# Kernel tuning notes

Measured on AMD Instinct MI355X. Metric: run time of the kernel, lower is better.

## Reference

```python
import math
import jax
import jax.numpy as jnp
from jax import lax

D_MODEL = 1024
BATCH = 16
SEQ = 4096
DEPTH = 1

GRID_W = 64
CTX_LEN = 256
NORM_EPS = 1e-6

POOL_WINDOWS = (2, 4, 8, 16)
N_POOL_GROUPS = 4
POOL_WIDTH = D_MODEL
POOL_GROUP = POOL_WIDTH // N_POOL_GROUPS

SSD_EXPAND = 2
D_INNER = SSD_EXPAND * D_MODEL
HEAD_DIM = 64
N_HEADS = D_INNER // HEAD_DIM
D_STATE = 128
N_BC_GROUPS = 4
CONV_K = 4
CONV_LEFT = CONV_K // 2
CHUNK = 128
N_DIR = 2
SSD_NORM_GROUPS = N_BC_GROUPS
CONV_DIM = D_INNER + 2 * N_BC_GROUPS * D_STATE

N_BRANCH = 2
OFF_POOL_V = 0
OFF_POOL_Z = OFF_POOL_V + POOL_WIDTH
OFF_SSD_Z = OFF_POOL_Z + POOL_WIDTH
OFF_GATE = OFF_SSD_Z + D_INNER
OFF_XBC = OFF_GATE + N_BRANCH * D_MODEL
OFF_DT = OFF_XBC + CONV_DIM
IN_COLS = OFF_DT + N_DIR * N_HEADS


def rmsnorm(x, w):
    xf = x.astype(jnp.float32)
    y = xf * lax.rsqrt(jnp.mean(xf * xf, axis=-1, keepdims=True) + NORM_EPS)
    return (y * w.astype(jnp.float32)).astype(x.dtype)


def adaln(cond, w_ada, b_ada):
    mod = jax.nn.silu(cond) @ w_ada + b_ada
    return jnp.split(mod, 3, axis=-1)


def centred_dwconv(u, w, b):
    l = u.shape[1]
    up = jnp.pad(u, ((0, 0), (CONV_LEFT, CONV_K - 1 - CONV_LEFT), (0, 0)))
    out = up[:, 0:l] * w[0]
    for k in range(1, CONV_K):
        out = out + up[:, k:k + l] * w[k]
    return out + b


def box_mean(v, k, axis):
    n = v.shape[axis]
    lo, hi = k // 2, k - 1 - k // 2
    cs = jnp.cumsum(v.astype(jnp.float32), axis=axis)
    pad = [(0, 0)] * v.ndim
    pad[axis] = (1, 0)
    cs = jnp.pad(cs, pad)
    t = jnp.arange(n)
    i_hi = jnp.minimum(t + hi + 1, n)
    i_lo = jnp.maximum(t - lo, 0)
    s = jnp.take(cs, i_hi, axis=axis) - jnp.take(cs, i_lo, axis=axis)
    shape = [1] * v.ndim
    shape[axis] = n
    cnt = (i_hi - i_lo).astype(jnp.float32).reshape(shape)
    return (s / cnt).astype(v.dtype)


def pool_mixer(v, pool_w, pool_scale, rows):
    b, l, _ = v.shape
    diffs = []
    for gi, k in enumerate(POOL_WINDOWS):
        vg = v[..., gi * POOL_GROUP:(gi + 1) * POOL_GROUP]
        if rows is None:
            m = box_mean(vg, k, 1)
        else:
            vg2 = vg.reshape(b, rows, GRID_W, POOL_GROUP)
            m = box_mean(box_mean(vg2, k, 1), k, 2).reshape(b, l, POOL_GROUP)
        diffs.append(m - vg)
    d = jnp.stack(diffs, axis=2)
    y = jnp.einsum('blgi,gio->blgo', d, pool_w).reshape(b, l, POOL_WIDTH)
    return y * pool_scale


def ssd_prep(xbc_raw, dt_raw, conv_w, conv_b, dt_bias, a_log):
    b, l, _ = xbc_raw.shape
    xbc = jax.nn.silu(centred_dwconv(xbc_raw, conv_w, conv_b))
    bc = N_BC_GROUPS * D_STATE
    xs = xbc[..., :D_INNER].reshape(b, l, N_HEADS, HEAD_DIM)
    Bm = xbc[..., D_INNER:D_INNER + bc].reshape(b, l, N_BC_GROUPS, D_STATE)
    Cm = xbc[..., D_INNER + bc:].reshape(b, l, N_BC_GROUPS, D_STATE)
    dt = jax.nn.softplus((dt_raw.reshape(b, l, N_DIR, N_HEADS) + dt_bias).astype(jnp.float32))
    A = -jnp.exp(a_log.astype(jnp.float32))
    return xs, Bm, Cm, dt, A


def ssd_scan(xs, dt, A, Bm, Cm, h0, with_output):
    b, l, h, p = xs.shape
    g, n = Bm.shape[2], Bm.shape[3]
    r = h // g
    nc = l // CHUNK
    a_cs = jnp.cumsum((dt * A).reshape(b, nc, CHUNK, g, r), axis=2)
    xdt = (xs * dt[..., None].astype(xs.dtype)).reshape(b, nc, CHUNK, g, r, p)
    Br = Bm.reshape(b, nc, CHUNK, g, n)
    a_last = a_cs[:, :, -1]
    to_end = jnp.exp(a_last[:, :, None] - a_cs).astype(xs.dtype)
    states = jnp.einsum('bcjgn,bcjgrp->bcgrpn', Br, xdt * to_end[..., None])
    chunk_decay = jnp.exp(a_last).astype(xs.dtype)
    if h0 is None:
        h0 = jnp.zeros((b, h, p, n), xs.dtype)

    def step(carry, inp):
        s, d = inp
        nxt = d[..., None, None] * carry + s
        return nxt, (carry if with_output else None)

    h_final, h_start = lax.scan(step, h0.reshape(b, g, r, p, n),
                                (jnp.moveaxis(states, 1, 0), jnp.moveaxis(chunk_decay, 1, 0)))
    h_final = h_final.reshape(b, h, p, n)
    if not with_output:
        return None, h_final
    h_start = jnp.moveaxis(h_start, 0, 1)
    Cr = Cm.reshape(b, nc, CHUNK, g, n)
    seg = a_cs[:, :, :, None] - a_cs[:, :, None]
    lower = jnp.tril(jnp.ones((CHUNK, CHUNK), dtype=bool))[:, :, None, None]
    L = jnp.exp(jnp.where(lower, seg, -jnp.inf)).astype(xs.dtype)
    cb = jnp.einsum('bcign,bcjgn->bcijg', Cr, Br)
    y_diag = jnp.einsum('bcijgr,bcjgrp->bcigrp', cb[..., None] * L, xdt)
    y_off = jnp.einsum('bcign,bcgrpn->bcigrp', Cr, h_start) * jnp.exp(a_cs).astype(xs.dtype)[..., None]
    return (y_diag + y_off).reshape(b, l, h, p), h_final


def bidir_ssd(xs, dt, A, Bm, Cm, h0_f, h0_b, with_output):
    fl = lambda t: jnp.flip(t, axis=1)
    y_f, st_f = ssd_scan(xs, dt[:, :, 0], A[0], Bm, Cm, h0_f, with_output)
    y_b, st_b = ssd_scan(fl(xs), fl(dt[:, :, 1]), A[1], fl(Bm), fl(Cm), h0_b, with_output)
    y = (y_f + fl(y_b)) if with_output else None
    return y, st_f, st_b


def gated_group_rmsnorm(y, z, w):
    b, l, d = y.shape
    u = (y * jax.nn.silu(z)).astype(jnp.float32).reshape(b, l, SSD_NORM_GROUPS, d // SSD_NORM_GROUPS)
    u = u * lax.rsqrt(jnp.mean(u * u, axis=-1, keepdims=True) + NORM_EPS)
    return (u.reshape(b, l, d) * w.astype(jnp.float32)).astype(y.dtype)


def mixer(h, w_in, b_merge, pool_w, pool_scale, conv_w, conv_b, dt_bias, a_log, d_skip, ssd_norm,
          w_proj_pool, w_proj_ssd, w_out, h0_f, h0_b, rows):
    b, l, _ = h.shape
    proj = h @ w_in
    v = proj[..., OFF_POOL_V:OFF_POOL_Z]
    z_pool = proj[..., OFF_POOL_Z:OFF_SSD_Z]
    z_ssd = proj[..., OFF_SSD_Z:OFF_GATE]
    gates = jax.nn.sigmoid(proj[..., OFF_GATE:OFF_XBC] + b_merge)
    xbc_raw = proj[..., OFF_XBC:OFF_DT]
    dt_raw = proj[..., OFF_DT:]
    y_pool = pool_mixer(v, pool_w, pool_scale, rows) * jax.nn.silu(z_pool)
    xs, Bm, Cm, dt, A = ssd_prep(xbc_raw, dt_raw, conv_w, conv_b, dt_bias, a_log)
    y_ssd, st_f, st_b = bidir_ssd(xs, dt, A, Bm, Cm, h0_f, h0_b, True)
    y_ssd = (y_ssd + d_skip[:, None] * xs).reshape(b, l, D_INNER)
    y_ssd = gated_group_rmsnorm(y_ssd, z_ssd, ssd_norm)
    merged = gates[..., :D_MODEL] * (y_pool @ w_proj_pool) + gates[..., D_MODEL:] * (y_ssd @ w_proj_ssd)
    return merged @ w_out, st_f, st_b


def context_states(hc, w_in, conv_w, conv_b, dt_bias, a_log):
    proj = hc @ w_in[:, OFF_XBC:]
    xs, Bm, Cm, dt, A = ssd_prep(proj[..., :CONV_DIM], proj[..., CONV_DIM:], conv_w, conv_b, dt_bias, a_log)
    _, st_f, st_b = bidir_ssd(xs, dt, A, Bm, Cm, None, None, False)
    return st_f, st_b


def _normal(key, shape, scale):
    return jax.random.normal(key, shape, jnp.float32) * scale


def setup_inputs(seed: int = 0) -> dict:
    key = jax.random.key(seed)
    ks = jax.random.split(key, 24)
    D = D_MODEL
    dt0 = jnp.exp(jax.random.uniform(ks[12], (DEPTH, N_DIR, N_HEADS), jnp.float32,
                                     minval=math.log(1e-3), maxval=math.log(1e-1)))
    return {
        'x': _normal(ks[0], (BATCH, SEQ, D), 1.0),
        'c': _normal(ks[1], (BATCH, D), 1.0),
        'ctx': _normal(ks[2], (BATCH, CTX_LEN, D), 1.0),
        'c_ctx': _normal(ks[3], (D,), 1.0),
        'w_ada': _normal(ks[4], (DEPTH, D, 3 * D), 0.5 * D ** -0.5),
        'b_ada': _normal(ks[5], (DEPTH, 3 * D), 0.02),
        'norm_pre': 1.0 + _normal(ks[6], (DEPTH, D), 0.05),
        'norm_post': 1.0 + _normal(ks[7], (DEPTH, D), 0.05),
        'w_in': _normal(ks[8], (DEPTH, D, IN_COLS), D ** -0.5),
        'b_merge': _normal(ks[9], (DEPTH, N_BRANCH * D), 0.02),
        'pool_w': _normal(ks[10], (DEPTH, N_POOL_GROUPS, POOL_GROUP, POOL_GROUP), POOL_GROUP ** -0.5),
        'pool_scale': 1.0 + _normal(ks[11], (DEPTH, POOL_WIDTH), 0.05),
        'conv_w': _normal(ks[13], (DEPTH, CONV_K, CONV_DIM), CONV_K ** -0.5),
        'conv_b': _normal(ks[14], (DEPTH, CONV_DIM), 0.02),
        'dt_bias': dt0 + jnp.log(-jnp.expm1(-dt0)),
        'a_log': jnp.log(jax.random.uniform(ks[15], (DEPTH, N_DIR, N_HEADS), jnp.float32, minval=1.0, maxval=16.0)),
        'd_skip': 1.0 + _normal(ks[16], (DEPTH, N_HEADS), 0.05),
        'ssd_norm': 1.0 + _normal(ks[17], (DEPTH, D_INNER), 0.05),
        'w_proj_pool': _normal(ks[18], (DEPTH, POOL_WIDTH, D), POOL_WIDTH ** -0.5),
        'w_proj_ssd': _normal(ks[19], (DEPTH, D_INNER, D), D_INNER ** -0.5),
        'w_out': _normal(ks[20], (DEPTH, D, D), D ** -0.5),
    }


def reference(x, c, ctx, c_ctx, w_ada, b_ada, norm_pre, norm_post, w_in, b_merge, pool_w, pool_scale,
              conv_w, conv_b, dt_bias, a_log, d_skip, ssd_norm, w_proj_pool, w_proj_ssd, w_out):
    rows = x.shape[1] // GRID_W
    for layer in range(DEPTH):
        shift, scale, gate = adaln(c[:, None, :], w_ada[layer], b_ada[layer])
        shift_c, scale_c, gate_c = adaln(c_ctx, w_ada[layer], b_ada[layer])
        hc = rmsnorm(ctx, norm_pre[layer]) * (1.0 + scale_c) + shift_c
        if layer + 1 < DEPTH:
            out_c, st_f, st_b = mixer(hc, w_in[layer], b_merge[layer], pool_w[layer], pool_scale[layer],
                                      conv_w[layer], conv_b[layer], dt_bias[layer], a_log[layer],
                                      d_skip[layer], ssd_norm[layer], w_proj_pool[layer],
                                      w_proj_ssd[layer], w_out[layer], None, None, None)
            ctx_next = ctx + gate_c * rmsnorm(out_c, norm_post[layer])
        else:
            st_f, st_b = context_states(hc, w_in[layer], conv_w[layer], conv_b[layer],
                                        dt_bias[layer], a_log[layer])
            ctx_next = ctx
        hx = rmsnorm(x, norm_pre[layer]) * (1.0 + scale) + shift
        out_x, _, _ = mixer(hx, w_in[layer], b_merge[layer], pool_w[layer], pool_scale[layer],
                            conv_w[layer], conv_b[layer], dt_bias[layer], a_log[layer],
                            d_skip[layer], ssd_norm[layer], w_proj_pool[layer],
                            w_proj_ssd[layer], w_out[layer], st_f, st_b, rows)
        x = x + gate * rmsnorm(out_x, norm_post[layer])
        ctx = ctx_next
    return x
```

## Files before the change

kernel.hip:

```cpp
#include <hip/hip_runtime.h>
#include <hip/hip_cooperative_groups.h>
#include <cstdio>
#include <cstdint>
namespace cg = cooperative_groups;
namespace pg8 {
#define PG8_LAS __attribute__((address_space(3)))
typedef unsigned short bf16_t;
typedef short bf16x8 __attribute__((ext_vector_type(8)));
typedef float f32x4 __attribute__((ext_vector_type(4)));
typedef unsigned u32x4 __attribute__((ext_vector_type(4)));
constexpr int BM = 256, BK = 64, HALF = 128, HTB = HALF * BK * 2  , STAGE_BYTES = 8 * HTB, NXCD = 8, WGM = 8;

__host__ __device__ __forceinline__ int lds_byte(int r, int c) { const int st = (r >> 4) * 2 + (c >> 5), rr = r & 15, cc = c & 31, ob = rr * 64 + cc * 2; return st * 1024 + (ob ^ (((ob >> 9) & 1) << 5)); }
__host__ __device__ __forceinline__ void stage_rc(int b, int& R, int& C) { const int st = b / 1024, sb = b % 1024, swz = sb ^ (((sb >> 9) & 1) << 5); R = (st >> 1) * 16 + swz / 64; C = (st & 1) * 32 + (swz % 64) / 2; }
__host__ __device__ __forceinline__ int perm32(int rho) { const int n = rho >> 4, i = rho & 15; return 8 * (i >> 2) + 4 * n + (i & 3); }

struct Unit { int pm, pn; };
struct Gemm { const bf16_t* A; const bf16_t* Bt; int lda, ldb, K, a_pn_off; };
struct StaticOrder {
    int nM, nN, nwg, G, c;
    __host__ __device__ void init(int M, int N, int G_, int c_) { nM = M / BM; nN = N / BM; nwg = nM * nN; G = G_; c = c_; }
    __host__ __device__ bool next(int i, Unit& u) const {
        const long L = (long)i * G + c; if (L >= nwg) return false;
        int wgid = (int)L; { const int q = nwg / NXCD, r = nwg % NXCD, xcd = wgid % NXCD, off = wgid / NXCD; wgid = (xcd < r ? xcd * (q + 1) : r * (q + 1) + (xcd - r) * q) + off; }
        const int nig = WGM * nN, gid = wgid / nig, fm = gid * WGM, gsz = (nM - fm) < WGM ? (nM - fm) : WGM;
        u.pm = fm + ((wgid % nig) % gsz); u.pn = (wgid % nig) / gsz; return true;
    }
    __device__ __forceinline__ void a_ready(const Unit&) const {}
    __device__ __forceinline__ void done(const Unit&) const {}
};
typedef float f32x2_cv __attribute__((ext_vector_type(2)));
typedef __bf16 bf16x2_cv __attribute__((ext_vector_type(2)));
__device__ __forceinline__ unsigned cvt_pk_bf16(float lo, float hi) { const f32x2_cv v = {lo, hi}; const bf16x2_cv b = __builtin_convertvector(v, bf16x2_cv); return __builtin_bit_cast(unsigned, b); }
template <class Epi, class Sched, bool ALIGN_EPI = false, bool SP2 = false>
__device__ __forceinline__ void gemm_phase(PG8_LAS unsigned char* lds, const Gemm g, const Sched& S, const Epi& E, int tid_in) {
    int tid_l = tid_in; asm volatile("" : "+v"(tid_l));
    const int tid = tid_l, wid = __builtin_amdgcn_readfirstlane(tid >> 6), lane = tid & 63, wr = wid >> 2, wc = wid & 3, fr = lane & 15, fq = lane >> 4;
    const int K = g.K, nt = K / BK;
    unsigned voffA[2], voffB[2];
#pragma unroll
    for (int i = 0; i < 2; ++i) { int R, C; stage_rc(tid * 16 + i * 8192, R, C); const int Rb = Epi::PERM ? ((R & ~31) + perm32(R & 31)) : R;
        voffA[i] = (unsigned)(R * g.lda + C) * 2u; voffB[i] = (unsigned)(Rb * g.ldb + C) * 2u; }
    const size_t kstep = (size_t)(BK * 2);
    const size_t hstepA = (size_t)HALF * g.lda * 2, hstepB = (size_t)HALF * g.ldb * 2;
    const size_t tstepA = 2 * hstepA, tstepB = 2 * hstepB, pnoffA = (size_t)g.a_pn_off * 2;
    const unsigned ldsw = (unsigned)wid * 1024u;
    const int aoff = lds_byte(wr * 64 + fr, fq * 8), boff = lds_byte(wc * 32 + fr, fq * 8);
#define PG8_SA(b, h) (((b) * 2 + (h)) * HTB)
#define PG8_SB(b, h) ((4 + (b) * 2 + (h)) * HTB)
#define PG8_STAGE(bufoff, gbase, voff) do { _Pragma("unroll") for (int _i = 0; _i < 2; ++_i) \
        __builtin_amdgcn_global_load_lds((const unsigned*)((const char*)(gbase) + (voff)[_i]), (PG8_LAS unsigned*)(lds + (bufoff) + ldsw + _i * 8192), 16, 0, 0); } while (0)
#define PG8_LDA(dst, b, h) do { _Pragma("unroll") for (int m = 0; m < 4; ++m) _Pragma("unroll") for (int k = 0; k < 2; ++k) dst[m][k] = *(const PG8_LAS bf16x8*)(lds + PG8_SA(b, h) + aoff + m * 2048 + k * 1024); } while (0)
#define PG8_LDB(dst, b, h) do { _Pragma("unroll") for (int n = 0; n < 2; ++n) _Pragma("unroll") for (int k = 0; k < 2; ++k) dst[n][k] = *(const PG8_LAS bf16x8*)(lds + PG8_SB(b, h) + boff + n * 2048 + k * 1024); } while (0)
#define PG8_MMA(ai, bj, At, Bt) do { __builtin_amdgcn_s_setprio(1); _Pragma("unroll") for (int m = 0; m < 4; ++m) _Pragma("unroll") for (int n = 0; n < 2; ++n) _Pragma("unroll") for (int k = 0; k < 2; ++k) \
        acc[ai][bj][m][n] = __builtin_amdgcn_mfma_f32_16x16x32_bf16(Bt[n][k], At[m][k], acc[ai][bj][m][n], 0, 0, 0); __builtin_amdgcn_s_setprio(0); } while (0)
#define PG8_WAIT_V(n) asm volatile("s_waitcnt vmcnt(" #n ")" ::: "memory")
#define PG8_WAIT_L(n) asm volatile("s_waitcnt lgkmcnt(" #n ")" ::: "memory")
#define PG8_BAR __builtin_amdgcn_s_barrier()
#define PG8_SCHED __builtin_amdgcn_sched_barrier(0)
    Unit cur, nxt; int ui = 0;
    if (!S.next(0, cur)) return;
    f32x4 acc[2][2][4][2];
#pragma unroll
    for (int a = 0; a < 2; ++a)
#pragma unroll
        for (int b = 0; b < 2; ++b)
#pragma unroll
            for (int m = 0; m < 4; ++m)
#pragma unroll
                for (int n = 0; n < 2; ++n) acc[a][b][m][n] = (f32x4){0.f, 0.f, 0.f, 0.f};
    bf16x8 At[4][2], B0[2][2], B1[2][2];
    const char* cA = (const char*)g.A + (size_t)cur.pm * tstepA + (size_t)cur.pn * pnoffA; const char* cB = (const char*)g.Bt + (size_t)cur.pn * tstepB;
    S.a_ready(cur);
    if constexpr (SP2) {
        PG8_STAGE(PG8_SB(0, 0), cB, voffB); PG8_STAGE(PG8_SB(0, 1), cB + hstepB, voffB); PG8_STAGE(PG8_SA(0, 0), cA, voffA); PG8_STAGE(PG8_SA(0, 1), cA + hstepA, voffA);
        if (wr == 1) PG8_BAR;
        PG8_WAIT_V(2); PG8_BAR;
        PG8_STAGE(PG8_SB(1, 0), cB + kstep, voffB); PG8_STAGE(PG8_SA(1, 0), cA + kstep, voffA); PG8_STAGE(PG8_SB(1, 1), cB + hstepB + kstep, voffB);
        PG8_WAIT_V(6); PG8_BAR;
    } else {
        PG8_STAGE(PG8_SB(0, 0), cB, voffB); PG8_STAGE(PG8_SA(0, 0), cA, voffA); PG8_STAGE(PG8_SB(0, 1), cB + hstepB, voffB); PG8_STAGE(PG8_SA(0, 1), cA + hstepA, voffA);
        if (wr == 1) PG8_BAR;
        PG8_WAIT_V(4); PG8_BAR;
        PG8_STAGE(PG8_SB(1, 0), cB + kstep, voffB); PG8_STAGE(PG8_SA(1, 0), cA + kstep, voffA); PG8_STAGE(PG8_SB(1, 1), cB + hstepB + kstep, voffB);
        PG8_WAIT_V(6); PG8_BAR;
    }
    for (;;) {
        const bool has_next = S.next(ui + 1, nxt);
        const char* nA = has_next ? (const char*)g.A + (size_t)nxt.pm * tstepA + (size_t)nxt.pn * pnoffA : cA; const char* nB = has_next ? (const char*)g.Bt + (size_t)nxt.pn * tstepB : cB;
        for (int t = 0; t < nt; t += 2) {
            const bool last = (t == nt - 2);
            const char* a1 = cA + (size_t)(t + 1) * kstep;
            const char* a2 = last ? nA : cA + (size_t)(t + 2) * kstep; const char* b2 = last ? nB : cB + (size_t)(t + 2) * kstep;
            const char* a3 = a2 + kstep; const char* b3 = b2 + kstep;
            if (last && has_next) S.a_ready(nxt);
            if constexpr (SP2) {
            PG8_LDB(B0, 0, 0); PG8_LDB(B1, 0, 1); PG8_SCHED; PG8_LDA(At, 0, 0); PG8_STAGE(PG8_SA(1, 1), a1 + hstepA, voffA);
            PG8_WAIT_V(8); PG8_WAIT_L(0); PG8_BAR; PG8_MMA(0, 0, At, B0); PG8_MMA(0, 1, At, B1); PG8_BAR; PG8_SCHED;
            PG8_LDA(At, 0, 1); PG8_STAGE(PG8_SB(0, 0), b2, voffB); PG8_STAGE(PG8_SB(0, 1), b2 + hstepB, voffB); PG8_STAGE(PG8_SA(0, 0), a2, voffA);
            PG8_WAIT_V(8); PG8_WAIT_L(0); PG8_BAR; PG8_MMA(1, 0, At, B0); PG8_MMA(1, 1, At, B1); PG8_BAR; PG8_SCHED;
            PG8_LDB(B0, 1, 0); PG8_LDB(B1, 1, 1); PG8_SCHED; PG8_LDA(At, 1, 0); PG8_STAGE(PG8_SA(0, 1), a2 + hstepA, voffA);
            PG8_WAIT_V(8); PG8_WAIT_L(0); PG8_BAR; PG8_MMA(0, 0, At, B0); PG8_MMA(0, 1, At, B1); PG8_BAR; PG8_SCHED;
            PG8_LDA(At, 1, 1); PG8_STAGE(PG8_SB(1, 0), b3, voffB); PG8_STAGE(PG8_SB(1, 1), b3 + hstepB, voffB); PG8_STAGE(PG8_SA(1, 0), a3, voffA);
            PG8_WAIT_V(8); PG8_WAIT_L(0); PG8_BAR; PG8_MMA(1, 0, At, B0); PG8_MMA(1, 1, At, B1); PG8_BAR; PG8_SCHED;
            } else {
            PG8_LDB(B0, 0, 0); PG8_SCHED; PG8_LDA(At, 0, 0); PG8_STAGE(PG8_SA(1, 1), a1 + hstepA, voffA);
            PG8_WAIT_L(8); PG8_BAR; PG8_WAIT_L(0); PG8_MMA(0, 0, At, B0); PG8_BAR; PG8_SCHED;
            PG8_LDB(B1, 0, 1); PG8_STAGE(PG8_SB(0, 0), b2, voffB);
            PG8_BAR; PG8_WAIT_L(0); PG8_MMA(0, 1, At, B1); PG8_BAR;
            PG8_LDA(At, 0, 1); PG8_STAGE(PG8_SA(0, 0), a2, voffA);
            PG8_BAR; PG8_WAIT_L(0); PG8_MMA(1, 0, At, B0); PG8_BAR; PG8_SCHED;
            PG8_STAGE(PG8_SB(0, 1), b2 + hstepB, voffB);
            PG8_WAIT_V(6); PG8_BAR; PG8_MMA(1, 1, At, B1); PG8_BAR;
            PG8_LDB(B0, 1, 0); PG8_SCHED; PG8_LDA(At, 1, 0); PG8_STAGE(PG8_SA(0, 1), a2 + hstepA, voffA);
            PG8_WAIT_L(8); PG8_BAR; PG8_WAIT_L(0); PG8_MMA(0, 0, At, B0); PG8_BAR; PG8_SCHED;
            PG8_LDB(B1, 1, 1); PG8_STAGE(PG8_SB(1, 0), b3, voffB);
            PG8_BAR; PG8_WAIT_L(0); PG8_MMA(0, 1, At, B1); PG8_BAR;
            PG8_LDA(At, 1, 1); PG8_STAGE(PG8_SA(1, 0), a3, voffA);
            PG8_BAR; PG8_WAIT_L(0); PG8_MMA(1, 0, At, B0); PG8_BAR; PG8_SCHED;
            PG8_STAGE(PG8_SB(1, 1), b3 + hstepB, voffB);
            PG8_WAIT_V(6); PG8_BAR; PG8_MMA(1, 1, At, B1); PG8_BAR;
            }
        }
        if constexpr (ALIGN_EPI) { if (wr == 0) PG8_BAR; }
        if constexpr (!Epi::AFTER_DRAIN) { E(acc, cur, wr, wc, fr, fq); S.done(cur); }
        if (!has_next) break;
#pragma unroll
        for (int a = 0; a < 2; ++a)
#pragma unroll
            for (int b = 0; b < 2; ++b)
#pragma unroll
                for (int m = 0; m < 4; ++m)
#pragma unroll
                    for (int n = 0; n < 2; ++n) acc[a][b][m][n] = (f32x4){0.f, 0.f, 0.f, 0.f};
        cur = nxt; cA = nA; cB = nB; ++ui;
        if constexpr (ALIGN_EPI) { if (wr == 1) PG8_BAR; }
    }
    PG8_WAIT_V(0);
    if constexpr (!ALIGN_EPI) { if (wr == 0) PG8_BAR; }
    PG8_BAR;
    if constexpr (Epi::AFTER_DRAIN) { E.fused(acc, cur, wr, wc, fr, fq, lds, wid, lane); S.done(cur); }
#undef PG8_SA
#undef PG8_SB
#undef PG8_STAGE
#undef PG8_LDA
#undef PG8_LDB
#undef PG8_MMA
#undef PG8_WAIT_V
#undef PG8_WAIT_L
#undef PG8_BAR
#undef PG8_SCHED
}
}
using pg8::bf16_t; using pg8::bf16x8; using pg8::f32x4; using pg8::u32x4; using pg8::cvt_pk_bf16;
#define LAS __attribute__((address_space(3)))
typedef unsigned u32x2 __attribute__((ext_vector_type(2)));
#define DI __device__ __forceinline__

constexpr int D = 1024, BATCH = 16, SEQ = 4096, CTXL = 256, NH = 32;
constexpr int INP = 9472;
constexpr int NB = 8, T = NB * SEQ, NGRP = BATCH / NB, CT = BATCH * CTXL;
constexpr float EPS = 1e-6f;
constexpr int NTHR = 512;
constexpr int LDS_BYTES = 147456;

constexpr size_t MiB = 1u << 20;
constexpr size_t al256(size_t x) { return (x + 255) & ~(size_t)255; }
constexpr size_t WS_WIN = 0;
constexpr size_t WS_WPP = WS_WIN + al256((size_t)INP * 1024 * 2);
constexpr size_t WS_WPS = WS_WPP + 2 * MiB;
constexpr size_t WS_WO = WS_WPS + 4 * MiB;
constexpr size_t WS_PW = WS_WO + 2 * MiB;
constexpr size_t WS_MOD = WS_PW + MiB / 2;
constexpr size_t WS_HC = WS_MOD + al256(17 * 3072 * 4);
constexpr size_t WS_CXBC = WS_HC + (size_t)CT * 1024 * 2;
constexpr size_t WS_CDT = WS_CXBC + (size_t)CT * 3072 * 2;
constexpr size_t WS_CXT = WS_CDT + (size_t)CT * 64 * 4;
constexpr size_t WS_CBT = WS_CXT + (size_t)CT * 2048 * 2;
constexpr size_t WS_CDTV = WS_CBT + (size_t)CT * 512 * 2;
constexpr size_t WS_CACS = WS_CDTV + (size_t)2 * CT * 32 * 4;
constexpr size_t WS_HX = WS_CACS + (size_t)2 * CT * 32 * 4;
constexpr size_t WS_V = WS_HX + (size_t)T * 1024 * 2;
constexpr size_t WS_SZS = WS_V + (size_t)T * 1024 * 2;
constexpr size_t WS_GATES = WS_SZS + (size_t)T * 2048 * 2;
constexpr size_t WS_XBC = WS_GATES + (size_t)T * 2048 * 2;
constexpr size_t WS_DTR = WS_XBC + (size_t)T * 3072 * 2;
constexpr size_t WS_XT = WS_DTR + (size_t)T * 64 * 4;
constexpr size_t WS_CG = WS_XT + (size_t)T * 2048 * 2;
constexpr size_t WS_BT = WS_CG + (size_t)T * 512 * 2;
constexpr size_t WS_GT = WS_BT + (size_t)T * 512 * 2;
constexpr size_t WS_DTV = WS_GT + (size_t)T * 512 * 2;
constexpr size_t WS_ACS = WS_DTV + (size_t)2 * T * 32 * 4;
constexpr size_t WS_END = WS_ACS + (size_t)2 * T * 32 * 4;
constexpr size_t WS_BAR = al256(WS_END);
constexpr size_t WS_YF = WS_XBC, WS_YP = WS_XBC + (size_t)T * 2048 * 2, WS_YB = WS_HX, WS_MRG = WS_HX;
static_assert(WS_BAR + 16384 <= 1024 * MiB, "workspace map");

DI float bflo(unsigned w) { return __uint_as_float(w << 16); }
DI float bfhi(unsigned w) { return __uint_as_float(w & 0xffff0000u); }
DI float silu_f(float x) { return x * __builtin_amdgcn_rcpf(1.f + __expf(-x)); }
DI float sigm_f(float x) { return __builtin_amdgcn_rcpf(1.f + __expf(-x)); }
DI float wave_sum(float v, int lane) {
#pragma unroll
    for (int o = 1; o < 64; o <<= 1) v += __int_as_float(__builtin_amdgcn_ds_bpermute((lane ^ o) << 2, __float_as_int(v)));
    return v;
}
DI u32x4 pack8(const float* o) { u32x4 w; w.x = cvt_pk_bf16(o[0], o[1]); w.y = cvt_pk_bf16(o[2], o[3]); w.z = cvt_pk_bf16(o[4], o[5]); w.w = cvt_pk_bf16(o[6], o[7]); return w; }
DI void unpack8(u32x4 w, float* o) { o[0] = bflo(w.x); o[1] = bfhi(w.x); o[2] = bflo(w.y); o[3] = bfhi(w.y); o[4] = bflo(w.z); o[5] = bfhi(w.z); o[6] = bflo(w.w); o[7] = bfhi(w.w); }
#define MFMA16(a, b, c) __builtin_amdgcn_mfma_f32_16x16x32_bf16((a), (b), (c), 0, 0, 0)

DI int fresh_lane() { unsigned m = ~0u; asm volatile("" : "+s"(m)); int l = (int)__builtin_amdgcn_mbcnt_hi(m, __builtin_amdgcn_mbcnt_lo(m, 0u)); asm volatile("" : "+v"(l)); return l; }
struct EpiInProj {
    static constexpr bool PERM = true, AFTER_DRAIN = false;
    bf16_t *V, *SZP, *SZS, *GATES, *XBC; float* DT; const float* b_merge; int pn_base;
    __device__ __forceinline__ void operator()(const f32x4 (&acc)[2][2][4][2], const pg8::Unit& u, int wr, int wc, int, int) const { const int ln_ = fresh_lane(), fr = ln_ & 15, fq = ln_ >> 4;
        const int pn = u.pn + pn_base; int mode, ldc, colt; bf16_t* O;
        if (pn < 4) { mode = 0; O = V; ldc = 1024; colt = pn * 256; }
        else if (pn < 8) { mode = 1; O = SZP; ldc = 1024; colt = (pn - 4) * 256; }
        else if (pn < 16) { mode = 1; O = SZS; ldc = 2048; colt = (pn - 8) * 256; }
        else if (pn < 24) { mode = 2; O = GATES; ldc = 2048; colt = (pn - 16) * 256; }
        else if (pn < 36) { mode = 0; O = XBC; ldc = 3072; colt = (pn - 24) * 256; }
        else { mode = 3; O = nullptr; ldc = 64; colt = 0; }
        const int row0 = u.pm * 256 + wr * 64 + fr;
        if (mode == 3) {
            if (wc < 2) {
#pragma unroll
                for (int ai = 0; ai < 2; ++ai)
#pragma unroll
                    for (int m = 0; m < 4; ++m) { float* rp = DT + (size_t)(row0 + ai * 128 + m * 16) * 64 + wc * 32 + 8 * fq;
                        *(f32x4*)rp = acc[ai][0][m][0]; *(f32x4*)(rp + 4) = acc[ai][0][m][1]; }
            }
            return;
        }
        const int col0 = colt + wc * 32 + 8 * fq;
#define INPROJ_WALK(...) \
        _Pragma("unroll") for (int ai = 0; ai < 2; ++ai) _Pragma("unroll") for (int m = 0; m < 4; ++m) { bf16_t* rowp = O + (size_t)(row0 + ai * 128 + m * 16) * ldc + col0; \
            _Pragma("unroll") for (int bj = 0; bj < 2; ++bj) { f32x4 v0 = acc[ai][bj][m][0], v1 = acc[ai][bj][m][1]; __VA_ARGS__ \
                u32x4 w; w.x = cvt_pk_bf16(v0[0], v0[1]); w.y = cvt_pk_bf16(v0[2], v0[3]); w.z = cvt_pk_bf16(v1[0], v1[1]); w.w = cvt_pk_bf16(v1[2], v1[3]); \
                *(u32x4*)(rowp + bj * 128) = w; } asm volatile("" ::: "memory"); }
        if (mode == 0) { INPROJ_WALK() }
        else if (mode == 1) { INPROJ_WALK(_Pragma("unroll") for (int e = 0; e < 4; ++e) { v0[e] = silu_f(v0[e]); v1[e] = silu_f(v1[e]); }) }
        else { INPROJ_WALK({ const f32x4 b0 = *(const f32x4*)(b_merge + col0 + bj * 128), b1 = *(const f32x4*)(b_merge + col0 + bj * 128 + 4);
                 _Pragma("unroll") for (int e = 0; e < 4; ++e) { v0[e] = sigm_f(v0[e] + b0[e]); v1[e] = sigm_f(v1[e] + b1[e]); } }) }
#undef INPROJ_WALK
    }
};
#define EPI_WALK(...) \
    const int row0_ = u.pm * 256 + wr * 64 + fr, col0_ = u.pn * 256 + wc * 32 + 8 * fq; \
    _Pragma("unroll") for (int ai = 0; ai < 2; ++ai) _Pragma("unroll") for (int m = 0; m < 4; ++m) { const size_t row = (size_t)(row0_ + ai * 128 + m * 16); \
    _Pragma("unroll") for (int bj = 0; bj < 2; ++bj) { const int col = col0_ + bj * 128; const f32x4 v0 = acc[ai][bj][m][0], v1 = acc[ai][bj][m][1]; __VA_ARGS__ } asm volatile("" ::: "memory"); }

struct EpiPool {
    static constexpr bool PERM = true, AFTER_DRAIN = false;
    bf16_t* YP; const bf16_t* SZP; const float* pscale;
    __device__ __forceinline__ void operator()(const f32x4 (&acc)[2][2][4][2], const pg8::Unit& u, int wr, int wc, int, int) const { const int ln_ = fresh_lane(), fr = ln_ & 15, fq = ln_ >> 4;
        EPI_WALK({ const f32x4 s0 = *(const f32x4*)(pscale + col), s1 = *(const f32x4*)(pscale + col + 4); float z[8]; unpack8(*(const u32x4*)(SZP + row * 1024 + col), z);
            float o[8]; o[0] = v0[0] * s0[0] * z[0]; o[1] = v0[1] * s0[1] * z[1]; o[2] = v0[2] * s0[2] * z[2]; o[3] = v0[3] * s0[3] * z[3];
            o[4] = v1[0] * s1[0] * z[4]; o[5] = v1[1] * s1[1] * z[5]; o[6] = v1[2] * s1[2] * z[6]; o[7] = v1[3] * s1[3] * z[7];
            *(u32x4*)(YP + row * 1024 + col) = pack8(o); })
    }
};
struct EpiM1 {
    static constexpr bool PERM = true, AFTER_DRAIN = false;
    float* TMP; const bf16_t* GATES;
    __device__ __forceinline__ void operator()(const f32x4 (&acc)[2][2][4][2], const pg8::Unit& u, int wr, int wc, int, int) const { const int ln_ = fresh_lane(), fr = ln_ & 15, fq = ln_ >> 4;
        EPI_WALK({ float gt[8]; unpack8(*(const u32x4*)(GATES + row * 2048 + col), gt);
            f32x4 o0, o1; o0[0] = v0[0] * gt[0]; o0[1] = v0[1] * gt[1]; o0[2] = v0[2] * gt[2]; o0[3] = v0[3] * gt[3]; o1[0] = v1[0] * gt[4]; o1[1] = v1[1] * gt[5]; o1[2] = v1[2] * gt[6]; o1[3] = v1[3] * gt[7];
            *(f32x4*)(TMP + row * 1024 + col) = o0; *(f32x4*)(TMP + row * 1024 + col + 4) = o1; })
    }
};
struct EpiM2 {
    static constexpr bool PERM = true, AFTER_DRAIN = false;
    const float* TMP; const bf16_t* GATES; bf16_t* MRG;
    __device__ __forceinline__ void operator()(const f32x4 (&acc)[2][2][4][2], const pg8::Unit& u, int wr, int wc, int, int) const { const int ln_ = fresh_lane(), fr = ln_ & 15, fq = ln_ >> 4;
        EPI_WALK({ float gt[8]; unpack8(*(const u32x4*)(GATES + row * 2048 + 1024 + col), gt);
            const f32x4 t0 = *(const f32x4*)(TMP + row * 1024 + col), t1 = *(const f32x4*)(TMP + row * 1024 + col + 4);
            float o[8]; o[0] = t0[0] + v0[0] * gt[0]; o[1] = t0[1] + v0[1] * gt[1]; o[2] = t0[2] + v0[2] * gt[2]; o[3] = t0[3] + v0[3] * gt[3];
            o[4] = t1[0] + v1[0] * gt[4]; o[5] = t1[1] + v1[1] * gt[5]; o[6] = t1[2] + v1[2] * gt[6]; o[7] = t1[3] + v1[3] * gt[7];
            *(u32x4*)(MRG + row * 1024 + col) = pack8(o); })
    }
};
struct EpiF32 {
    static constexpr bool PERM = true, AFTER_DRAIN = false;
    float* O;
    __device__ __forceinline__ void operator()(const f32x4 (&acc)[2][2][4][2], const pg8::Unit& u, int wr, int wc, int, int) const { const int ln_ = fresh_lane(), fr = ln_ & 15, fq = ln_ >> 4;
        EPI_WALK({ *(f32x4*)(O + row * 1024 + col) = v0; *(f32x4*)(O + row * 1024 + col + 4) = v1; })
    }
};
DI void transpose_item(const float* W, int K, int N, bf16_t* WT, int ldo, int row_off, LAS float* scr, int item, int lane) {
    const int nblk = N / 32, kb = item / nblk, nb = item % nblk, k0 = 64 * kb, n0 = 32 * nb;
#pragma unroll 8
    for (int i = 0; i < 32; ++i) { const int kk = 2 * i + (lane >> 5); scr[kk * 33 + (lane & 31)] = W[(size_t)(k0 + kk) * N + n0 + (lane & 31)]; }
    asm volatile("s_waitcnt lgkmcnt(0)" ::: "memory");
    const int c = lane & 7;
#pragma unroll
    for (int j = 0; j < 4; ++j) { const int n = (lane >> 3) + 8 * j; const LAS float* s = scr + (8 * c) * 33 + n;
        u32x4 o; o.x = cvt_pk_bf16(s[0 * 33], s[1 * 33]); o.y = cvt_pk_bf16(s[2 * 33], s[3 * 33]); o.z = cvt_pk_bf16(s[4 * 33], s[5 * 33]); o.w = cvt_pk_bf16(s[6 * 33], s[7 * 33]);
        *(u32x4*)(WT + (size_t)(row_off + n0 + n) * ldo + k0 + 8 * c) = o; }
    asm volatile("s_waitcnt lgkmcnt(0)" ::: "memory");
}
DI void mod_item(LAS unsigned char* lds, const float* c, const float* c_ctx, const float* w_ada, const float* b_ada, float* MOD, int item, int tid) {
    LAS float* sS = (LAS float*)lds;
    LAS float* sP = (LAS float*)(lds + 17 * 1024 * 4);
    for (int i = tid; i < 17 * 1024; i += NTHR) { const float v = i < 16 * 1024 ? c[i] : c_ctx[i - 16 * 1024]; sS[i] = silu_f(v); }
    __syncthreads();
    const int col = tid & 63, kseg = tid >> 6, n = item * 64 + col;
    float acc[17];
#pragma unroll
    for (int r = 0; r < 17; ++r) acc[r] = 0.f;
    for (int k = kseg * 128; k < kseg * 128 + 128; ++k) { const float w = w_ada[(size_t)k * 3072 + n];
#pragma unroll
        for (int r = 0; r < 17; ++r) acc[r] += sS[r * 1024 + k] * w; }
#pragma unroll
    for (int r = 0; r < 17; ++r) sP[(kseg * 17 + r) * 64 + col] = acc[r];
    __syncthreads();
    for (int i = tid; i < 17 * 64; i += NTHR) { const int r = i >> 6, cc = i & 63; float s = b_ada[item * 64 + cc];
#pragma unroll
        for (int q = 0; q < 8; ++q) s += sP[(q * 17 + r) * 64 + cc];
        MOD[r * 3072 + item * 64 + cc] = s; }
    __syncthreads();
}
DI void modnorm_row(const float* xrow, const float* npre, const float* mod, bf16_t* orow, int lane) {
    f32x4 v[4]; float ss = 0.f;
#pragma unroll
    for (int j = 0; j < 4; ++j) { v[j] = *(const f32x4*)(xrow + 4 * lane + 256 * j); ss += (v[j].x * v[j].x + v[j].y * v[j].y) + (v[j].z * v[j].z + v[j].w * v[j].w); }
    const float rstd = rsqrtf(wave_sum(ss, lane) * (1.f / 1024.f) + EPS);
#pragma unroll
    for (int j = 0; j < 4; ++j) { const int c0 = 4 * lane + 256 * j; const f32x4 w = *(const f32x4*)(npre + c0), sh = *(const f32x4*)(mod + c0), sc = *(const f32x4*)(mod + 1024 + c0);
        f32x4 o;
#pragma unroll
        for (int e = 0; e < 4; ++e) o[e] = v[j][e] * rstd * w[e] * (1.f + sc[e]) + sh[e];
        u32x2 p; p.x = cvt_pk_bf16(o[0], o[1]); p.y = cvt_pk_bf16(o[2], o[3]); *(u32x2*)(orow + c0) = p; }
}
DI void final_row(float* yrow, const float* xrow, const float* npost, const float* gate, int lane) {
    f32x4 v[4]; float ss = 0.f;
#pragma unroll
    for (int j = 0; j < 4; ++j) { v[j] = *(const f32x4*)(yrow + 4 * lane + 256 * j); ss += (v[j].x * v[j].x + v[j].y * v[j].y) + (v[j].z * v[j].z + v[j].w * v[j].w); }
    const float rstd = rsqrtf(wave_sum(ss, lane) * (1.f / 1024.f) + EPS);
#pragma unroll
    for (int j = 0; j < 4; ++j) { const int c0 = 4 * lane + 256 * j; const f32x4 w = *(const f32x4*)(npost + c0), g = *(const f32x4*)(gate + c0), x = *(const f32x4*)(xrow + c0);
        f32x4 o;
#pragma unroll
        for (int e = 0; e < 4; ++e) o[e] = x[e] + g[e] * (v[j][e] * rstd * w[e]);
        *(f32x4*)(yrow + c0) = o; }
}
DI void gnorm_item(bf16_t* yf, const bf16_t* yb, const bf16_t* szs, const float* w, int lane) {
    float a[8], b[8], z[8], u[8]; unpack8(*(const u32x4*)(yf + lane * 8), a); unpack8(*(const u32x4*)(yb + lane * 8), b); unpack8(*(const u32x4*)(szs + lane * 8), z);
    float ss = 0.f;
#pragma unroll
    for (int e = 0; e < 8; ++e) { u[e] = (a[e] + b[e]) * z[e]; ss += u[e] * u[e]; }
    const float r = rsqrtf(wave_sum(ss, lane) * (1.f / 512.f) + EPS);
    const f32x4 w0 = *(const f32x4*)(w + lane * 8), w1 = *(const f32x4*)(w + lane * 8 + 4);
    float o[8];
#pragma unroll
    for (int e = 0; e < 4; ++e) { o[e] = u[e] * r * w0[e]; o[4 + e] = u[4 + e] * r * w1[e]; }
    *(u32x4*)(yf + lane * 8) = pack8(o);
}

constexpr int RS = 272;
DI void conv_xs_wave(LAS unsigned char* wl, const bf16_t* src, int L, int c, int hb, bf16_t* dst_tile, const float* conv_w, const float* conv_b, int lane) {
    const int cp = lane & 31, th = lane >> 5, ch = hb * 64 + 2 * cp;
    float w0[4], w1[4];
#pragma unroll
    for (int k = 0; k < 4; ++k) { w0[k] = conv_w[k * 3072 + ch]; w1[k] = conv_w[k * 3072 + ch + 1]; }
    const float b0 = conv_b[ch], b1 = conv_b[ch + 1];
    const int t0 = c * 128 + th * 64 - 2;
    unsigned raw[67];
#pragma unroll
    for (int r = 0; r < 67; ++r) { const int t = t0 + r; raw[r] = 0u; if (t >= 0 && t < L) raw[r] = *(const unsigned*)(src + (size_t)t * 3072 + ch); }
#pragma unroll
    for (int blk = 0; blk < 8; ++blk) { float o0[8], o1[8];
#pragma unroll
        for (int u = 0; u < 8; ++u) { float s0 = b0, s1 = b1;
#pragma unroll
            for (int k = 0; k < 4; ++k) { s0 += w0[k] * bflo(raw[blk * 8 + u + k]); s1 += w1[k] * bfhi(raw[blk * 8 + u + k]); }
            o0[u] = silu_f(s0); o1[u] = silu_f(s1); }
        *(LAS u32x4*)(wl + (2 * cp) * RS + (th * 64 + blk * 8) * 2) = pack8(o0);
        *(LAS u32x4*)(wl + (2 * cp + 1) * RS + (th * 64 + blk * 8) * 2) = pack8(o1); }
    asm volatile("s_waitcnt lgkmcnt(0)" ::: "memory");
#pragma unroll
    for (int q = 0; q < 16; ++q) { const int row = q * 4 + (lane >> 4), cb = (lane & 15) * 16;
        *(u32x4*)((char*)dst_tile + row * 256 + cb) = *(const LAS u32x4*)(wl + row * RS + cb); }
    asm volatile("s_waitcnt lgkmcnt(0)" ::: "memory");
}
DI void conv_bc_item(LAS unsigned char* lds, const bf16_t* src, int L, int c, int g, bf16_t* bt_tile, bf16_t* cg_rows, bf16_t* gt_tile, const float* conv_w, const float* conv_b, int tid) {
    LAS unsigned char* sB = lds; LAS unsigned char* sC = lds + 128 * RS;
    {
        const int p_ = tid & 127, tq = tid >> 7, mat = p_ >> 6, n2 = 2 * (p_ & 63), ch = 2048 + mat * 512 + g * 128 + n2;
        LAS unsigned char* sM = mat ? sC : sB;
        float w0[4], w1[4];
#pragma unroll
        for (int k = 0; k < 4; ++k) { w0[k] = conv_w[k * 3072 + ch]; w1[k] = conv_w[k * 3072 + ch + 1]; }
        const float b0 = conv_b[ch], b1 = conv_b[ch + 1];
        unsigned raw[4][11];
#pragma unroll
        for (int ps = 0; ps < 4; ++ps)
#pragma unroll
            for (int r = 0; r < 11; ++r) { const int t = c * 128 + (ps * 4 + tq) * 8 - 2 + r; raw[ps][r] = 0u; if (t >= 0 && t < L) raw[ps][r] = *(const unsigned*)(src + (size_t)t * 3072 + ch); }
#pragma unroll
        for (int ps = 0; ps < 4; ++ps) { const int tk0 = (ps * 4 + tq) * 8; float o0[8], o1[8];
#pragma unroll
            for (int u = 0; u < 8; ++u) { float s0 = b0, s1 = b1;
#pragma unroll
                for (int k = 0; k < 4; ++k) { s0 += w0[k] * bflo(raw[ps][u + k]); s1 += w1[k] * bfhi(raw[ps][u + k]); }
                o0[u] = silu_f(s0); o1[u] = silu_f(s1);
                *(LAS unsigned*)(sM + (tk0 + u) * RS + n2 * 2) = cvt_pk_bf16(o0[u], o1[u]); }
            if (mat == 0) { *(u32x4*)(bt_tile + (size_t)n2 * 128 + tk0) = pack8(o0); *(u32x4*)(bt_tile + (size_t)(n2 + 1) * 128 + tk0) = pack8(o1); } }
    }
    __syncthreads();
    if (cg_rows) { const int row = tid >> 2, cb = (tid & 3) * 64;
#pragma unroll
        for (int q = 0; q < 4; ++q) *(u32x4*)((char*)(cg_rows + (size_t)row * 512) + cb + q * 16) = *(const LAS u32x4*)(sC + row * RS + cb + q * 16); }
    if (gt_tile) { const int wid = tid >> 6, lane = tid & 63, fr = lane & 15, fq = lane >> 4;
        f32x4 acc[8];
#pragma unroll
        for (int jb = 0; jb < 8; ++jb) acc[jb] = (f32x4){0.f, 0.f, 0.f, 0.f};
#pragma unroll
        for (int ks = 0; ks < 4; ++ks) { const bf16x8 cf = *(const LAS bf16x8*)(sC + (16 * wid + fr) * RS + (ks * 32 + fq * 8) * 2);
#pragma unroll
            for (int jb = 0; jb < 8; ++jb) { const bf16x8 bfr = *(const LAS bf16x8*)(sB + (jb * 16 + fr) * RS + (ks * 32 + fq * 8) * 2); acc[jb] = MFMA16(bfr, cf, acc[jb]); } }
#pragma unroll
        for (int jb = 0; jb < 8; ++jb) { u32x2 p; p.x = cvt_pk_bf16(acc[jb][0], acc[jb][1]); p.y = cvt_pk_bf16(acc[jb][2], acc[jb][3]);
            *(u32x2*)(gt_tile + (size_t)(16 * wid + fr) * 128 + jb * 16 + fq * 4) = p; } }
    __syncthreads();
}
DI void dt_item(LAS unsigned char* lds, const float* dtr, int L, int c, float* dtv, float* acs, size_t dir_stride, const float* dt_bias, const float* a_log, int tid) {
    LAS float* sTot = (LAS float*)lds;
    const int col = tid & 63, seg = tid >> 6, dir = col >> 5, h = col & 31;
    const float bias = dt_bias[col], A = -__expf(a_log[col]);
    float dtl[16], cs[16];
#pragma unroll
    for (int u = 0; u < 16; ++u) { const float x = dtr[(size_t)(c * 128 + seg * 16 + u) * 64 + col] + bias; dtl[u] = x > 20.f ? x : log1pf(expf(x)); }
    float run = 0.f;
    if (dir == 0) {
#pragma unroll
        for (int u = 0; u < 16; ++u) { run += dtl[u] * A; cs[u] = run; }
    } else {
#pragma unroll
        for (int u = 15; u >= 0; --u) { run += dtl[u] * A; cs[u] = run; }
    }
    sTot[seg * 64 + col] = run;
    __syncthreads();
    float off = 0.f;
#pragma unroll
    for (int s = 0; s < 8; ++s) { const float v = sTot[s * 64 + col]; if (dir == 0 ? (s < seg) : (s > seg)) off += v; }
    const size_t o = (size_t)dir * dir_stride + (size_t)h * L + c * 128 + seg * 16;
#pragma unroll
    for (int q = 0; q < 4; ++q) { *(f32x4*)(dtv + o + 4 * q) = (f32x4){dtl[4 * q], dtl[4 * q + 1], dtl[4 * q + 2], dtl[4 * q + 3]};
        *(f32x4*)(acs + o + 4 * q) = (f32x4){cs[4 * q] + off, cs[4 * q + 1] + off, cs[4 * q + 2] + off, cs[4 * q + 3] + off}; }
    __syncthreads();
}
DI void pool_wave(LAS unsigned char* wl, const bf16_t* v, bf16_t* dd, int r, int gi, int cq, int lane) {
    LAS float* sV = (LAS float*)wl;
    const int k = 2 << gi, lo = k >> 1, hi = k - 1 - lo;
    const int c8 = lane & 7, wq = lane >> 3, ch = gi * 256 + cq * 64 + c8 * 8;
    const int r_lo = max(r - lo, 0), r_hi = min(r + hi + 1, 64);
    const float inv_r = 1.f / (float)(r_hi - r_lo);
    float acc[8][8]; u32x4 ctr[8];
#pragma unroll
    for (int q = 0; q < 8; ++q) { ctr[q] = (u32x4){0u, 0u, 0u, 0u};
#pragma unroll
        for (int e = 0; e < 8; ++e) acc[q][e] = 0.f; }
    for (int rr = r_lo; rr < r_hi; ++rr) { u32x4 x[8];
#pragma unroll
        for (int q = 0; q < 8; ++q) x[q] = *(const u32x4*)(v + ((size_t)(rr * 64 + wq * 8 + q) * 1024 + ch));
#pragma unroll
        for (int q = 0; q < 8; ++q) { float f[8]; unpack8(x[q], f);
#pragma unroll
            for (int e = 0; e < 8; ++e) acc[q][e] += f[e];
            if (rr == r) ctr[q] = x[q]; } }
#pragma unroll
    for (int q = 0; q < 8; ++q) { LAS float* p = sV + (wq * 8 + q) * 68 + c8 * 8;
        *(LAS f32x4*)p = (f32x4){acc[q][0] * inv_r, acc[q][1] * inv_r, acc[q][2] * inv_r, acc[q][3] * inv_r};
        *(LAS f32x4*)(p + 4) = (f32x4){acc[q][4] * inv_r, acc[q][5] * inv_r, acc[q][6] * inv_r, acc[q][7] * inv_r}; }
    asm volatile("s_waitcnt lgkmcnt(0)" ::: "memory");
    const int wb = wq * 8;
    f32x4 s0 = (f32x4){0.f, 0.f, 0.f, 0.f}, s1 = s0;
    for (int ww = max(wb - lo, 0); ww < min(wb + hi + 1, 64); ++ww) { const LAS float* p = sV + ww * 68 + c8 * 8; s0 += *(const LAS f32x4*)p; s1 += *(const LAS f32x4*)(p + 4); }
#pragma unroll
    for (int q = 0; q < 8; ++q) { const int w = wb + q, w_lo = max(w - lo, 0), w_hi = min(w + hi + 1, 64);
        const float inv_w = 1.f / (float)(w_hi - w_lo); float cv[8]; unpack8(ctr[q], cv); float o[8];
#pragma unroll
        for (int e = 0; e < 4; ++e) { o[e] = s0[e] * inv_w - cv[e]; o[4 + e] = s1[e] * inv_w - cv[4 + e]; }
        *(u32x4*)(dd + ((size_t)(r * 64 + w) * 1024 + ch)) = pack8(o);
        if (q < 7) { const int wa = w + 1 + hi, ws_ = w - lo;
            if (wa < 64) { const LAS float* p = sV + wa * 68 + c8 * 8; s0 += *(const LAS f32x4*)p; s1 += *(const LAS f32x4*)(p + 4); }
            if (ws_ >= 0) { const LAS float* p = sV + ws_ * 68 + c8 * 8; s0 -= *(const LAS f32x4*)p; s1 -= *(const LAS f32x4*)(p + 4); } } }
    asm volatile("s_waitcnt lgkmcnt(0)" ::: "memory");
}
DI void ssd_phase(LAS unsigned char* lds, const unsigned char* ws, const float* d_skip_p, int b0, int vcu, int G, int tid_in) {
    int tid_l = tid_in; asm volatile("" : "+v"(tid_l));
    const int tid = tid_l, wid = __builtin_amdgcn_readfirstlane(tid >> 6), lane = tid & 63, fr = lane & 15, fq = lane >> 4;
    constexpr int TILE = 64 * RS, OFF_HB = 2 * TILE, OFF_SC = 4 * TILE;
    const unsigned lb = (unsigned)(size_t)lds;
    unsigned a_frag = lb + fr * RS + fq * 16, a_f = lb + OFF_SC + fq * 32, a_xw = lb + (tid >> 3) * RS + (tid & 7) * 32, a_hw = lb + OFF_HB + fr * RS + wid * 32 + fq * 8, a_sw = lb + OFF_SC + tid * 4,
             a_ai = lb + OFF_SC + 512 + (wid * 16 + fr) * 4;
    asm volatile("" : "+v"(a_frag), "+v"(a_f), "+v"(a_xw), "+v"(a_hw), "+v"(a_sw), "+v"(a_ai));
    unsigned ln_bt = (wid * 16 + fr) * 256 + fq * 16, ln_cg = (wid * 16 + fr) * 1024 + fq * 16, ln_xt = tid * 32, ln_da = tid * 4, ln_y = (wid * 16 + fr) * 4096 + fq * 8;
    asm volatile("" : "+v"(ln_bt), "+v"(ln_cg), "+v"(ln_xt), "+v"(ln_da), "+v"(ln_y));
#define XTF(q, pb, ks) (*(const LAS bf16x8*)(a_frag + ((q) * TILE + (pb) * 16 * RS + (ks) * 64)))
#define HBF(q, pb, ks) (*(const LAS bf16x8*)(a_frag + (OFF_HB + (q) * TILE + (pb) * 16 * RS + (ks) * 64)))
#define SCV(q, arr, ks, half) (*(const LAS f32x4*)(a_f + ((q) * 1536 + (arr) * 512 + (ks) * 128 + (half) * 16)))
    for (int pair = vcu; pair < NB * 32; pair += G) {
        const int hh = pair & 7, g = (pair >> 3) & 3, bl = pair >> 5, h = g * 8 + hh, bg = b0 + bl;
        const float dsk = d_skip_p[h];
        f32x4 accH[2][4];
        u32x4 xt0[2], xt1[2]; bf16x8 bt[2][4], gt[2][4], cgf[2][4]; float r_dt[2], r_acs[2], r_alast[2];
#pragma unroll
        for (int q = 0; q < 2; ++q) { xt0[q] = (u32x4){0u, 0u, 0u, 0u}; xt1[q] = xt0[q]; r_dt[q] = 0.f; r_acs[q] = 0.f; r_alast[q] = 0.f;
#pragma unroll
            for (int k = 0; k < 4; ++k) { accH[q][k] = (f32x4){0.f, 0.f, 0.f, 0.f}; bt[q][k] = (bf16x8){0, 0, 0, 0, 0, 0, 0, 0}; gt[q][k] = bt[q][k]; cgf[q][k] = bt[q][k]; } }
#define UNI(v_) asm volatile("" : "+s"(v_))
#define SSD_LOAD_XT_DA(q, s_) do { const int s__ = (s_); unsigned xo, dof, aof; \
        if (s__ < 2) { const int cc = q == 0 ? s__ : 1 - s__; xo = (unsigned)WS_CXT + (unsigned)((bg * 2 + cc) * 2048 + h * 64) * 256u; const unsigned o = ((unsigned)((q * 16 + bg) * 32 + h) * 256u + cc * 128) * 4u; dof = (unsigned)WS_CDTV + o; aof = (unsigned)WS_CACS + o; } \
        else { const int c_ = q == 0 ? s__ - 2 : 33 - s__; xo = (unsigned)WS_XT + (unsigned)((bl * 32 + c_) * 2048 + h * 64) * 256u; const unsigned o = ((unsigned)((q * NB + bl) * 32 + h) * 4096u + c_ * 128) * 4u; dof = (unsigned)WS_DTV + o; aof = (unsigned)WS_ACS + o; } \
        UNI(xo); UNI(dof); UNI(aof); const unsigned char* xp = ws + xo; const unsigned char* dp = ws + dof; const unsigned char* ap = ws + aof; \
        xt0[q] = *(const u32x4*)(xp + ln_xt); xt1[q] = *(const u32x4*)(xp + ln_xt + 16); \
        if (tid < 128) { r_dt[q] = *(const float*)(dp + ln_da); r_acs[q] = *(const float*)(ap + ln_da); } r_alast[q] = *(const float*)(ap + (q == 0 ? 127 * 4 : 0)); } while (0)
#define SSD_LOAD_BT(q, s_) do { const int s__ = (s_); unsigned bo; \
        if (s__ < 2) { const int cc = q == 0 ? s__ : 1 - s__; bo = (unsigned)WS_CBT + (unsigned)((bg * 2 + cc) * 512 + g * 128) * 256u; } \
        else { const int c_ = q == 0 ? s__ - 2 : 33 - s__; bo = (unsigned)WS_BT + (unsigned)((bl * 32 + c_) * 512 + g * 128) * 256u; } \
        UNI(bo); const unsigned char* bp = ws + bo; \
        _Pragma("unroll") for (int ks = 0; ks < 4; ++ks) bt[q][ks] = *(const bf16x8*)(bp + ln_bt + ks * 64); } while (0)
#define SSD_LOAD_GT_CG(q, s_) do { const int c_ = q == 0 ? (s_) - 2 : 33 - (s_); \
        unsigned go = (unsigned)WS_GT + (unsigned)(((bl * 32 + c_) * 4 + g) * 128) * 256u, co = (unsigned)WS_CG + (unsigned)(bl * 4096 + c_ * 128) * 1024u + g * 256; \
        UNI(go); UNI(co); const unsigned char* gp = ws + go; const unsigned char* cp_ = ws + co; \
        _Pragma("unroll") for (int ks = 0; ks < 4; ++ks) { gt[q][ks] = *(const bf16x8*)(gp + ln_bt + ks * 64); cgf[q][ks] = *(const bf16x8*)(cp_ + ln_cg + ks * 64); } } while (0)
        SSD_LOAD_XT_DA(0, 0); SSD_LOAD_XT_DA(1, 0); SSD_LOAD_BT(0, 0); SSD_LOAD_BT(1, 0);
        for (int s = 0; s < 34; ++s) {
            float alast[2];
#pragma unroll
            for (int q = 0; q < 2; ++q) {
                *(LAS u32x4*)(a_xw + q * TILE) = xt0[q]; *(LAS u32x4*)(a_xw + (q * TILE + 16)) = xt1[q];
#pragma unroll
                for (int pb = 0; pb < 4; ++pb) { u32x2 pk; pk.x = cvt_pk_bf16(accH[q][pb][0], accH[q][pb][1]); pk.y = cvt_pk_bf16(accH[q][pb][2], accH[q][pb][3]);
                    *(LAS u32x2*)(a_hw + (q * TILE + pb * 16 * RS)) = pk; }
                alast[q] = r_alast[q];
                if (tid < 128) { *(LAS float*)(a_sw + q * 1536) = r_dt[q]; *(LAS float*)(a_sw + (q * 1536 + 512)) = r_acs[q]; *(LAS float*)(a_sw + (q * 1536 + 1024)) = r_dt[q] * __expf(alast[q] - r_acs[q]); }
            }
            __syncthreads();
            if (s + 1 < 34) { SSD_LOAD_XT_DA(0, s + 1); SSD_LOAD_XT_DA(1, s + 1); }
            if (s >= 2) {
#pragma unroll
              for (int q = 0; q < 2; ++q) {
                const int c_ = q == 0 ? s - 2 : 33 - s;
                f32x4 accD[4];
#pragma unroll
                for (int pb = 0; pb < 4; ++pb) accD[pb] = (f32x4){0.f, 0.f, 0.f, 0.f};
                int i_l = wid * 16 + fr; asm volatile("" : "+v"(i_l)); const int i = i_l;
                const float acs_i = *(const LAS float*)(a_ai + q * 1536);
                const float ei = __expf(acs_i);
#pragma unroll
                for (int ks = 0; ks < 4; ++ks) { float cv[8]; unpack8(__builtin_bit_cast(u32x4, cgf[q][ks]), cv);
#pragma unroll
                    for (int e = 0; e < 8; ++e) cv[e] *= ei;
                    const bf16x8 cs = __builtin_bit_cast(bf16x8, pack8(cv));
#pragma unroll
                    for (int pb = 0; pb < 4; ++pb) { const bf16x8 a = HBF(q, pb, ks); accD[pb] = MFMA16(a, cs, accD[pb]); } }
#pragma unroll
                for (int ks = 0; ks < 4; ++ks) {
                    const bool need = q == 0 ? (ks <= (wid >> 1)) : (ks >= (wid >> 1));
                    if (need) {
                        const int j0 = ks * 32 + fq * 8;
                        const f32x4 a0 = SCV(q, 1, ks, 0), a1 = SCV(q, 1, ks, 1), d0 = SCV(q, 0, ks, 0), d1 = SCV(q, 0, ks, 1);
                        float gv[8]; unpack8(__builtin_bit_cast(u32x4, gt[q][ks]), gv); float mv[8];
#pragma unroll
                        for (int e = 0; e < 8; ++e) { const int j = j0 + e; const float aj = e < 4 ? a0[e & 3] : a1[e & 3], dj = e < 4 ? d0[e & 3] : d1[e & 3];
                            const bool valid = q == 0 ? (j <= i) : (j >= i);
                            float val = gv[e] * __expf(acs_i - aj) * dj; if (q == 0 && j == i) val += dsk;
                            mv[e] = valid ? val : 0.f; }
                        const bf16x8 mf = __builtin_bit_cast(bf16x8, pack8(mv));
#pragma unroll
                        for (int pb = 0; pb < 4; ++pb) { const bf16x8 a = XTF(q, pb, ks); accD[pb] = MFMA16(a, mf, accD[pb]); }
                    }
                }
                unsigned yo = (unsigned)(q == 0 ? WS_YF : WS_YB) + ((unsigned)(bl * 4096 + c_ * 128) * 2048u + h * 64) * 2u; UNI(yo);
                unsigned char* yrow = (unsigned char*)ws + yo + ln_y;
#pragma unroll
                for (int pb = 0; pb < 4; ++pb) { u32x2 pk; pk.x = cvt_pk_bf16(accD[pb][0], accD[pb][1]); pk.y = cvt_pk_bf16(accD[pb][2], accD[pb][3]);
                    *(u32x2*)(yrow + pb * 32) = pk; }
                if (s + 1 < 34) SSD_LOAD_GT_CG(q, s + 1);
              }
            } else if (s + 1 >= 2) { SSD_LOAD_GT_CG(0, s + 1); SSD_LOAD_GT_CG(1, s + 1); }
#pragma unroll
            for (int q = 0; q < 2; ++q) {
                const float dec = __expf(alast[q]);
#pragma unroll
                for (int pb = 0; pb < 4; ++pb) accH[q][pb] *= dec;
#pragma unroll
                for (int ks = 0; ks < 4; ++ks) {
                    const f32x4 w0 = SCV(q, 2, ks, 0), w1 = SCV(q, 2, ks, 1);
                    float bv[8]; unpack8(__builtin_bit_cast(u32x4, bt[q][ks]), bv);
#pragma unroll
                    for (int e = 0; e < 4; ++e) { bv[e] *= w0[e]; bv[4 + e] *= w1[e]; }
                    const bf16x8 bw = __builtin_bit_cast(bf16x8, pack8(bv));
#pragma unroll
                    for (int pb = 0; pb < 4; ++pb) { const bf16x8 xf = XTF(q, pb, ks); accH[q][pb] = MFMA16(bw, xf, accH[q][pb]); } }
                if (s + 1 < 34) SSD_LOAD_BT(q, s + 1);
            }
            __syncthreads();
        }
#undef SSD_LOAD_XT_DA
#undef SSD_LOAD_BT
#undef SSD_LOAD_GT_CG
#undef UNI
#undef XTF
#undef HBF
#undef SCV
    }
}

#define RLX_AGENT __ATOMIC_RELAXED, __HIP_MEMORY_SCOPE_AGENT
#define XB_TMO      128
#define XB_XCNT(j)  (256  + 64 * (j))
#define XB_XSUB(j)  (1280 + 64 * (j))
#define XB_XGEN(j)  (2304 + 64 * (j))
#define XB_TOP      3328
#define XB_TOPGEN   3392
#define XCD_BAR_WORDS 3456
#define XB_SPIN_CAP (1u << 18)

__device__ __forceinline__ unsigned xb_ld(unsigned* p)              { return __hip_atomic_load(p, __ATOMIC_RELAXED, __HIP_MEMORY_SCOPE_AGENT); }
__device__ __forceinline__ unsigned xb_add(unsigned* p, unsigned v) { return __hip_atomic_fetch_add(p, v, __ATOMIC_RELAXED, __HIP_MEMORY_SCOPE_AGENT); }
__device__ __forceinline__ unsigned xb_xcc_id() { return (unsigned)__builtin_amdgcn_s_getreg((3 << 11) | 20) & 0xFu; }
#define XB_SPIN(cond, bar) do { unsigned _sp = 0; while (cond) { __builtin_amdgcn_s_sleep(1); \
    if ((++_sp & 255u) == 0u) { if (xb_ld(&(bar)[XB_TMO])) break; if (_sp > XB_SPIN_CAP) { atomicAdd(&(bar)[XB_TMO], 1u); break; } } } } while (0)

struct XcdBarrier {
    unsigned* bar; unsigned x;
    volatile LAS unsigned* st;
};

__device__ __forceinline__ XcdBarrier xcd_barrier_post(unsigned* bar, volatile LAS unsigned* st) {
    XcdBarrier b; b.bar = bar; b.x = xb_xcc_id(); b.st = st;
    if (threadIdx.x == 0) (void)xb_add(&bar[XB_XCNT(b.x)], 1u);
    return b;
}
__device__ __forceinline__ void xcd_barrier_complete(unsigned* bar, unsigned x, unsigned& nloc, unsigned& nx) {
    const unsigned G = gridDim.x * gridDim.y * gridDim.z;
    unsigned sum, cnt, mine, sp = 0u;
    for (;;) {
        sum = 0u; cnt = 0u; mine = 0u;
#pragma unroll
        for (unsigned j = 0; j < 16; ++j) { const unsigned c = xb_ld(&bar[XB_XCNT(j)]); sum += c; cnt += (c > 0u) ? 1u : 0u; mine = (j == x) ? c : mine; }
        if (sum == G) break;
        __builtin_amdgcn_s_sleep(1);
        if ((++sp & 255u) == 0u) { if (xb_ld(&bar[XB_TMO])) break; if (sp > XB_SPIN_CAP) { atomicAdd(&bar[XB_TMO], 1u); break; } }
    }
    nloc = mine > 0u ? mine : 1u; nx = cnt > 0u ? cnt : 1u;
}

__device__ __forceinline__ void xcd_barrier(const XcdBarrier& b, bool leader) {
    asm volatile("s_waitcnt vmcnt(0)" ::: "memory");
    __syncthreads();
    if (leader) {
        unsigned* bar = b.bar;
        __builtin_amdgcn_s_waitcnt(0);
        unsigned nloc = b.st[0], nx = b.st[1];
        if (nloc == 0u) { xcd_barrier_complete(bar, b.x, nloc, nx); b.st[0] = nloc; b.st[1] = nx; }
        const unsigned old = xb_add(&bar[XB_XSUB(b.x)], 1u);
        const unsigned gen = old / nloc;
        if (old + 1u == (gen + 1u) * nloc) {
            __builtin_amdgcn_fence(__ATOMIC_RELEASE, "agent");
            asm volatile("s_waitcnt vmcnt(0)" ::: "memory");
            const unsigned og = xb_add(&bar[XB_TOP], 1u);
            const unsigned tg = og / nx;
            if (og + 1u == (tg + 1u) * nx) xb_add(&bar[XB_TOPGEN], 1u);
            else XB_SPIN(xb_ld(&bar[XB_TOPGEN]) == tg, bar);
            __builtin_amdgcn_fence(__ATOMIC_ACQUIRE, "agent");
            xb_add(&bar[XB_XGEN(b.x)], 1u);
            asm volatile("s_waitcnt vmcnt(0)" ::: "memory");
        } else {
            XB_SPIN(xb_ld(&bar[XB_XGEN(b.x)]) == gen, bar);
            __builtin_amdgcn_fence(__ATOMIC_ACQUIRE, "agent");
            asm volatile("s_waitcnt vmcnt(0)" ::: "memory");
        }
    }
    __syncthreads();
}

struct Args { const float* in[21]; float* out; unsigned char* ws; int ph_lo, ph_hi; };
static_assert(sizeof(Args) == 23 * 8 + 8, "Args has no padding");


#define IN_(k) (args.in[k])
#define x_in IN_(0)
#define c_in IN_(1)
#define ctx IN_(2)
#define c_ctx IN_(3)
#define w_ada IN_(4)
#define b_ada IN_(5)
#define norm_pre IN_(6)
#define norm_post IN_(7)
#define w_in IN_(8)
#define b_merge IN_(9)
#define pool_w IN_(10)
#define pool_scale IN_(11)
#define conv_w IN_(12)
#define conv_b IN_(13)
#define dt_bias IN_(14)
#define a_log IN_(15)
#define d_skip IN_(16)
#define ssd_norm IN_(17)
#define w_proj_pool IN_(18)
#define w_proj_ssd IN_(19)
#define w_out IN_(20)
#define out_p (args.out)
#define WSB(off) ((bf16_t*)(ws_l + (off)))
#define WSF(off) ((float*)(ws_l + (off)))
#define WIN WSB(WS_WIN)
#define WPP WSB(WS_WPP)
#define WPS WSB(WS_WPS)
#define WO WSB(WS_WO)
#define PW WSB(WS_PW)
#define MOD WSF(WS_MOD)
#define HC WSB(WS_HC)
#define CXBC WSB(WS_CXBC)
#define CXT WSB(WS_CXT)
#define CBT WSB(WS_CBT)
#define CDT WSF(WS_CDT)
#define CDTV WSF(WS_CDTV)
#define CACS WSF(WS_CACS)
#define HX WSB(WS_HX)
#define V WSB(WS_V)
#define SZS WSB(WS_SZS)
#define GATES WSB(WS_GATES)
#define XBC WSB(WS_XBC)
#define DTR WSF(WS_DTR)
#define DTV WSF(WS_DTV)
#define ACS WSF(WS_ACS)
#define XT WSB(WS_XT)
#define CG WSB(WS_CG)
#define BT WSB(WS_BT)
#define GT WSB(WS_GT)
#define YF WSB(WS_YF)
#define YP WSB(WS_YP)
#define YB WSB(WS_YB)
#define MRG WSB(WS_MRG)
__global__ void __launch_bounds__(NTHR, 2) fwd_megakernel(Args args) {
    extern __shared__ __attribute__((aligned(16))) unsigned char lds_raw[];
    cg::grid_group grid = cg::this_grid();
    LAS unsigned char* lds = (LAS unsigned char*)lds_raw;
    grid.sync();
    { volatile LAS unsigned* st0 = (volatile LAS unsigned*)(lds + LDS_BYTES - 64); if (threadIdx.x < 16) st0[threadIdx.x] = 0u; }
    __syncthreads();
    const XcdBarrier bar = xcd_barrier_post((unsigned*)(args.ws + WS_BAR), (volatile LAS unsigned*)(lds + LDS_BYTES - 64));
    const int G = gridDim.x, bx = blockIdx.x, NGW = G * 8, wave_k = __builtin_amdgcn_readfirstlane((int)threadIdx.x >> 6);
    const int lo = args.ph_lo, hi = args.ph_hi;
    int ph = 0;
#ifndef PROBE_MASK
#define PROBE_MASK 0
#endif
#define PHASE_BEGIN(id_) if (lo <= ph && ph < hi) { for (int rep_ = 0; rep_ <= ((PROBE_MASK >> (id_)) & 1); ++rep_) { int tid_l = wave_k * 64 + fresh_lane(); asm volatile("" : "+v"(tid_l)); const int tid = tid_l, lane = tid & 63, wave = wave_k; \
        int vcu_l = (G % 8 == 0) ? (bx % 8) * (G / 8) + bx / 8 : bx; asm volatile("" : "+s"(vcu_l)); const int vcu = vcu_l, gw = vcu * 8 + wave; (void)tid; (void)lane; (void)gw; \
        unsigned char* ws_l = args.ws; asm volatile("" : "+s"(ws_l));
#define PHASE_END } } ++ph; if (lo < ph && ph < hi) xcd_barrier(bar, wave_k == 0 && fresh_lane() == 0);

    PHASE_BEGIN(0)
        for (int it = vcu; it < 48; it += G) mod_item(lds, c_in, c_ctx, w_ada, b_ada, MOD, it, tid);
        LAS float* scr = (LAS float*)(lds + wave * 16384);
        constexpr int I_IN = 16 * 290, I_PP = 16 * 32, I_PS = 32 * 32, I_O = 16 * 32, I_PW = 4 * 8;
        for (int it = gw; it < I_IN + I_PP + I_PS + I_O + 4 * I_PW; it += NGW) {
            int r = it;
            if (r < I_IN) { transpose_item(w_in, 1024, 9280, WIN, 1024, 0, scr, r, lane); continue; } r -= I_IN;
            if (r < I_PP) { transpose_item(w_proj_pool, 1024, 1024, WPP, 1024, 0, scr, r, lane); continue; } r -= I_PP;
            if (r < I_PS) { transpose_item(w_proj_ssd, 2048, 1024, WPS, 2048, 0, scr, r, lane); continue; } r -= I_PS;
            if (r < I_O) { transpose_item(w_out, 1024, 1024, WO, 1024, 0, scr, r, lane); continue; } r -= I_O;
            { const int gq = r / I_PW; transpose_item(pool_w + (size_t)gq * 65536, 256, 256, PW, 256, gq * 256, scr, r % I_PW, lane); }
        }
    PHASE_END
    PHASE_BEGIN(1)
        for (int m = gw; m < CT; m += NGW) modnorm_row(ctx + (size_t)m * 1024, norm_pre, MOD + 16 * 3072, HC + (size_t)m * 1024, lane);
        for (int m = gw; m < T; m += NGW) modnorm_row(x_in + (size_t)m * 1024, norm_pre, MOD + (m >> 12) * 3072, HX + (size_t)m * 1024, lane);
    PHASE_END
    for (int grp = 0; grp < NGRP; ++grp) {
        const int b0 = grp * NB; const size_t tok0 = (size_t)b0 * SEQ;
        float* outg = out_p + tok0 * 1024;
        bf16_t* SZP = (bf16_t*)outg; bf16_t* DD = (bf16_t*)outg + (size_t)T * 1024;
        PHASE_BEGIN(2)
            if (grp == 0) {
                pg8::Gemm g{HC, WIN + (size_t)24 * 256 * 1024, 1024, 1024, 1024, 0}; pg8::StaticOrder S; S.init(CT, 13 * 256, G, bx);
                EpiInProj E{nullptr, nullptr, nullptr, nullptr, CXBC, CDT, b_merge, 24};
                pg8::gemm_phase<EpiInProj, pg8::StaticOrder, true, true>(lds, g, S, E, tid);
            }
            { pg8::Gemm g{HX, WIN, 1024, 1024, 1024, 0}; pg8::StaticOrder S; S.init(T, INP, G, bx);
              EpiInProj E{V, SZP, SZS, GATES, XBC, DTR, b_merge, 0};
              pg8::gemm_phase<EpiInProj, pg8::StaticOrder, true, true>(lds, g, S, E, tid); }
        PHASE_END
        PHASE_BEGIN(3)
            if (grp == 0) {
                for (int it = vcu; it < 16 * 2 * 4; it += G) { const int g = it & 3, cc = (it >> 2) & 1, b = it >> 3;
                    conv_bc_item(lds, CXBC + (size_t)b * CTXL * 3072, CTXL, cc, g, CBT + ((size_t)((b * 2 + cc) * 512 + g * 128)) * 128, nullptr, nullptr, conv_w, conv_b, tid); }
                for (int it = vcu; it < 16 * 2; it += G) { const int cc = it & 1, b = it >> 1;
                    dt_item(lds, CDT + (size_t)b * CTXL * 64, CTXL, cc, CDTV + (size_t)b * 32 * CTXL, CACS + (size_t)b * 32 * CTXL, (size_t)16 * 32 * CTXL, dt_bias, a_log, tid); }
            }
            for (int it = vcu; it < NB * 32 * 4; it += G) { const int g = it & 3, cc = (it >> 2) & 31, b = it >> 7;
                conv_bc_item(lds, XBC + (size_t)b * SEQ * 3072, SEQ, cc, g, BT + ((size_t)((b * 32 + cc) * 512 + g * 128)) * 128, CG + ((size_t)(b * SEQ + cc * 128)) * 512 + g * 128,
                             GT + ((size_t)(((b * 32 + cc) * 4 + g) * 128)) * 128, conv_w, conv_b, tid); }
            for (int it = vcu; it < NB * 32; it += G) { const int cc = it & 31, b = it >> 5;
                dt_item(lds, DTR + (size_t)b * SEQ * 64, SEQ, cc, DTV + (size_t)b * 32 * SEQ, ACS + (size_t)b * 32 * SEQ, (size_t)NB * 32 * SEQ, dt_bias, a_log, tid); }
            { LAS unsigned char* wl = lds + wave * (64 * RS);
              if (grp == 0) for (int it = gw; it < 16 * 2 * 32; it += NGW) { const int hb = it & 31, cc = (it >> 5) & 1, b = it >> 6;
                    conv_xs_wave(wl, CXBC + (size_t)b * CTXL * 3072, CTXL, cc, hb, CXT + ((size_t)((b * 2 + cc) * 2048 + hb * 64)) * 128, conv_w, conv_b, lane); }
              for (int it = gw; it < NB * 32 * 32; it += NGW) { const int hb = it & 31, cc = (it >> 5) & 31, b = it >> 10;
                    conv_xs_wave(wl, XBC + (size_t)b * SEQ * 3072, SEQ, cc, hb, XT + ((size_t)((b * 32 + cc) * 2048 + hb * 64)) * 128, conv_w, conv_b, lane); }
              for (int it = gw; it < NB * 64 * 16; it += NGW) { const int cq = it & 3, gi = (it >> 2) & 3, r = (it >> 4) & 63, b = it >> 10;
                    pool_wave(wl, V + (size_t)b * SEQ * 1024, DD + (size_t)b * SEQ * 1024, r, gi, cq, lane); } }
        PHASE_END
        PHASE_BEGIN(4)
            ssd_phase(lds, ws_l, d_skip, b0, vcu, G, tid);
        PHASE_END
        PHASE_BEGIN(5)
            for (int it = gw; it < T * 4; it += NGW) { const int gq = it & 3; const size_t m = (size_t)(it >> 2);
                gnorm_item(YF + m * 2048 + gq * 512, YB + m * 2048 + gq * 512, SZS + m * 2048 + gq * 512, ssd_norm + gq * 512, lane); }
            asm volatile("s_waitcnt vmcnt(0)" ::: "memory"); __syncthreads();
            { pg8::Gemm g{DD, PW, 1024, 256, 256, 256}; pg8::StaticOrder S; S.init(T, 1024, G, bx);
              EpiPool E{YP, SZP, pool_scale};
              pg8::gemm_phase<EpiPool, pg8::StaticOrder, true, true>(lds, g, S, E, tid); }
        PHASE_END
        PHASE_BEGIN(6)
            { pg8::Gemm g{YP, WPP, 1024, 1024, 1024, 0}; pg8::StaticOrder S; S.init(T, 1024, G, bx);
              EpiM1 E{outg, GATES};
              pg8::gemm_phase<EpiM1, pg8::StaticOrder, true, true>(lds, g, S, E, tid); }
            asm volatile("s_waitcnt vmcnt(0)" ::: "memory"); __syncthreads();
            { pg8::Gemm g{YF, WPS, 2048, 2048, 2048, 0}; pg8::StaticOrder S; S.init(T, 1024, G, bx);
              EpiM2 E{outg, GATES, MRG};
              pg8::gemm_phase<EpiM2, pg8::StaticOrder, true, true>(lds, g, S, E, tid); }
        PHASE_END
        PHASE_BEGIN(7)
            { pg8::Gemm g{MRG, WO, 1024, 1024, 1024, 0}; pg8::StaticOrder S; S.init(T, 1024, G, bx);
              EpiF32 E{outg};
              pg8::gemm_phase<EpiF32, pg8::StaticOrder, true, true>(lds, g, S, E, tid); }
        PHASE_END
        PHASE_BEGIN(8)
            for (int m = gw; m < T; m += NGW) { const size_t row = tok0 + m; final_row(out_p + row * 1024, x_in + row * 1024, norm_post, MOD + (row >> 12) * 3072 + 2048, lane); }
            if (grp + 1 < NGRP) for (int m = gw; m < T; m += NGW) { const size_t row = tok0 + T + m; modnorm_row(x_in + row * 1024, norm_pre, MOD + (row >> 12) * 3072, HX + (size_t)m * 1024, lane); }
        PHASE_END
    }
#undef PHASE_BEGIN
#undef PHASE_END
}

#undef x_in
#undef c_in
#undef ctx
#undef c_ctx
#undef w_ada
#undef b_ada
#undef norm_pre
#undef norm_post
#undef w_in
#undef b_merge
#undef pool_w
#undef pool_scale
#undef conv_w
#undef conv_b
#undef dt_bias
#undef a_log
#undef d_skip
#undef ssd_norm
#undef w_proj_pool
#undef w_proj_ssd
#undef w_out
#undef out_p
#undef WIN
#undef WPP
#undef WPS
#undef WO
#undef PW
#undef MOD
#undef HC
#undef CXBC
#undef CXT
#undef CBT
#undef CDT
#undef CDTV
#undef CACS
#undef HX
#undef V
#undef SZS
#undef GATES
#undef XBC
#undef DTR
#undef DTV
#undef ACS
#undef XT
#undef CG
#undef BT
#undef GT
#undef YF
#undef YP
#undef YB
#undef MRG
extern "C" void kernel_launch(void* const* d_in, const int* in_sizes, int n_in, void* d_out, int out_size, void* d_ws, size_t ws_size, hipStream_t stream) {
    static int grid = 0;
    if (grid == 0) {
        int dev = 0, cus = 0, per_cu = 0;
        (void)hipGetDevice(&dev); (void)hipDeviceGetAttribute(&cus, hipDeviceAttributeMultiprocessorCount, dev);
        (void)hipFuncSetAttribute((const void*)fwd_megakernel, hipFuncAttributeMaxDynamicSharedMemorySize, LDS_BYTES);
        (void)hipOccupancyMaxActiveBlocksPerMultiprocessor(&per_cu, (const void*)fwd_megakernel, NTHR, LDS_BYTES);
        if (per_cu < 1) per_cu = 1;
        grid = cus * per_cu;
        if (n_in != 21 || ws_size < WS_END) { fprintf(stderr, "kernel_launch: unexpected n_in %d / ws %zu\n", n_in, ws_size); }
        (void)hipGetLastError();
    }
    (void)hipMemsetAsync((char*)d_ws + WS_BAR, 0, 16384, stream);
    Args a{};
    for (int i = 0; i < 21; ++i) a.in[i] = (const float*)d_in[i];
    a.out = (float*)d_out; a.ws = (unsigned char*)d_ws; a.ph_lo = 0; a.ph_hi = 1 << 20;
    void* kargs[] = {&a};
    hipError_t e = hipLaunchCooperativeKernel((const void*)fwd_megakernel, dim3(grid), dim3(NTHR), kargs, LDS_BYTES, stream);
    if (e != hipSuccess) fprintf(stderr, "cooperative launch failed: %s (grid %d)\n", hipGetErrorString(e), grid);
}
```

Before: 3.681 ms.

## Use global address-space pointers, prefetch epilogue loads, restructure SSD decay math

Casts loads and stores to address_space(1) and asserts that kernel pointers are global, so the compiler can emit global instead of flat memory instructions. Rewrites the pool, M1 and M2 GEMM epilogues to software-prefetch the next row's side inputs while the current row is computed, and hoists the bias and scale loads. In the SSD phase it switches to exp2-based decay, applies the chunk scale after the MFMA instead of rescaling C, changes the CG layout and uses per-block rank-1 factors for off-diagonal blocks. It also replaces some barriers with LDS-only ones. These are several separate changes with a layout change and precision/ordering risk.

```diff
diff --git a/kernel.hip b/kernel.hip
--- a/kernel.hip
+++ b/kernel.hip
@@ -154,6 +154,7 @@
 }
 using pg8::bf16_t; using pg8::bf16x8; using pg8::f32x4; using pg8::u32x4; using pg8::cvt_pk_bf16;
 #define LAS __attribute__((address_space(3)))
+#define GAS __attribute__((address_space(1)))
 typedef unsigned u32x2 __attribute__((ext_vector_type(2)));
 #define DI __device__ __forceinline__
 
@@ -228,7 +229,7 @@
                 for (int ai = 0; ai < 2; ++ai)
 #pragma unroll
                     for (int m = 0; m < 4; ++m) { float* rp = DT + (size_t)(row0 + ai * 128 + m * 16) * 64 + wc * 32 + 8 * fq;
-                        *(f32x4*)rp = acc[ai][0][m][0]; *(f32x4*)(rp + 4) = acc[ai][0][m][1]; }
+                        *(GAS f32x4*)rp = acc[ai][0][m][0]; *(GAS f32x4*)(rp + 4) = acc[ai][0][m][1]; }
             }
             return;
         }
@@ -237,11 +238,12 @@
         _Pragma("unroll") for (int ai = 0; ai < 2; ++ai) _Pragma("unroll") for (int m = 0; m < 4; ++m) { bf16_t* rowp = O + (size_t)(row0 + ai * 128 + m * 16) * ldc + col0; \
             _Pragma("unroll") for (int bj = 0; bj < 2; ++bj) { f32x4 v0 = acc[ai][bj][m][0], v1 = acc[ai][bj][m][1]; __VA_ARGS__ \
                 u32x4 w; w.x = cvt_pk_bf16(v0[0], v0[1]); w.y = cvt_pk_bf16(v0[2], v0[3]); w.z = cvt_pk_bf16(v1[0], v1[1]); w.w = cvt_pk_bf16(v1[2], v1[3]); \
-                *(u32x4*)(rowp + bj * 128) = w; } asm volatile("" ::: "memory"); }
+                *(GAS u32x4*)(rowp + bj * 128) = w; } asm volatile("" ::: "memory"); }
         if (mode == 0) { INPROJ_WALK() }
         else if (mode == 1) { INPROJ_WALK(_Pragma("unroll") for (int e = 0; e < 4; ++e) { v0[e] = silu_f(v0[e]); v1[e] = silu_f(v1[e]); }) }
-        else { INPROJ_WALK({ const f32x4 b0 = *(const f32x4*)(b_merge + col0 + bj * 128), b1 = *(const f32x4*)(b_merge + col0 + bj * 128 + 4);
-                 _Pragma("unroll") for (int e = 0; e < 4; ++e) { v0[e] = sigm_f(v0[e] + b0[e]); v1[e] = sigm_f(v1[e] + b1[e]); } }) }
+        else { f32x4 bm[2][2];
+            _Pragma("unroll") for (int bj = 0; bj < 2; ++bj) { bm[bj][0] = *(const GAS f32x4*)(b_merge + col0 + bj * 128); bm[bj][1] = *(const GAS f32x4*)(b_merge + col0 + bj * 128 + 4); }
+            INPROJ_WALK({ _Pragma("unroll") for (int e = 0; e < 4; ++e) { v0[e] = sigm_f(v0[e] + bm[bj][0][e]); v1[e] = sigm_f(v1[e] + bm[bj][1][e]); } }) }
 #undef INPROJ_WALK
     }
 };
@@ -250,111 +252,155 @@
     _Pragma("unroll") for (int ai = 0; ai < 2; ++ai) _Pragma("unroll") for (int m = 0; m < 4; ++m) { const size_t row = (size_t)(row0_ + ai * 128 + m * 16); \
     _Pragma("unroll") for (int bj = 0; bj < 2; ++bj) { const int col = col0_ + bj * 128; const f32x4 v0 = acc[ai][bj][m][0], v1 = acc[ai][bj][m][1]; __VA_ARGS__ } asm volatile("" ::: "memory"); }
 
+#define EPI_ROW(g_) ((size_t)(row0_ + ((g_) >> 2) * 128 + ((g_) & 3) * 16))
 struct EpiPool {
     static constexpr bool PERM = true, AFTER_DRAIN = false;
     bf16_t* YP; const bf16_t* SZP; const float* pscale;
     __device__ __forceinline__ void operator()(const f32x4 (&acc)[2][2][4][2], const pg8::Unit& u, int wr, int wc, int, int) const { const int ln_ = fresh_lane(), fr = ln_ & 15, fq = ln_ >> 4;
-        EPI_WALK({ const f32x4 s0 = *(const f32x4*)(pscale + col), s1 = *(const f32x4*)(pscale + col + 4); float z[8]; unpack8(*(const u32x4*)(SZP + row * 1024 + col), z);
-            float o[8]; o[0] = v0[0] * s0[0] * z[0]; o[1] = v0[1] * s0[1] * z[1]; o[2] = v0[2] * s0[2] * z[2]; o[3] = v0[3] * s0[3] * z[3];
-            o[4] = v1[0] * s1[0] * z[4]; o[5] = v1[1] * s1[1] * z[5]; o[6] = v1[2] * s1[2] * z[6]; o[7] = v1[3] * s1[3] * z[7];
-            *(u32x4*)(YP + row * 1024 + col) = pack8(o); })
+        const int row0_ = u.pm * 256 + wr * 64 + fr, col0_ = u.pn * 256 + wc * 32 + 8 * fq;
+        f32x4 ps[2][2];
+#pragma unroll
+        for (int bj = 0; bj < 2; ++bj) { ps[bj][0] = *(const GAS f32x4*)(pscale + col0_ + bj * 128); ps[bj][1] = *(const GAS f32x4*)(pscale + col0_ + bj * 128 + 4); }
+        u32x4 cur[2], nxt[2];
+#pragma unroll
+        for (int bj = 0; bj < 2; ++bj) { cur[bj] = *(const GAS u32x4*)(SZP + EPI_ROW(0) * 1024 + col0_ + bj * 128); nxt[bj] = cur[bj]; }
+#pragma unroll
+        for (int g = 0; g < 8; ++g) { const int ai = g >> 2, m = g & 3;
+            if (g < 7) {
+#pragma unroll
+                for (int bj = 0; bj < 2; ++bj) nxt[bj] = *(const GAS u32x4*)(SZP + EPI_ROW(g + 1) * 1024 + col0_ + bj * 128); }
+            asm volatile("" ::: "memory");
+#pragma unroll
+            for (int bj = 0; bj < 2; ++bj) { const f32x4 v0 = acc[ai][bj][m][0], v1 = acc[ai][bj][m][1]; float z[8]; unpack8(cur[bj], z); float o[8];
+#pragma unroll
+                for (int e = 0; e < 4; ++e) { o[e] = v0[e] * ps[bj][0][e] * z[e]; o[4 + e] = v1[e] * ps[bj][1][e] * z[4 + e]; }
+                *(GAS u32x4*)(YP + EPI_ROW(g) * 1024 + col0_ + bj * 128) = pack8(o); }
+#pragma unroll
+            for (int bj = 0; bj < 2; ++bj) cur[bj] = nxt[bj]; }
     }
 };
 struct EpiM1 {
     static constexpr bool PERM = true, AFTER_DRAIN = false;
     float* TMP; const bf16_t* GATES;
     __device__ __forceinline__ void operator()(const f32x4 (&acc)[2][2][4][2], const pg8::Unit& u, int wr, int wc, int, int) const { const int ln_ = fresh_lane(), fr = ln_ & 15, fq = ln_ >> 4;
-        EPI_WALK({ float gt[8]; unpack8(*(const u32x4*)(GATES + row * 2048 + col), gt);
-            f32x4 o0, o1; o0[0] = v0[0] * gt[0]; o0[1] = v0[1] * gt[1]; o0[2] = v0[2] * gt[2]; o0[3] = v0[3] * gt[3]; o1[0] = v1[0] * gt[4]; o1[1] = v1[1] * gt[5]; o1[2] = v1[2] * gt[6]; o1[3] = v1[3] * gt[7];
-            *(f32x4*)(TMP + row * 1024 + col) = o0; *(f32x4*)(TMP + row * 1024 + col + 4) = o1; })
+        const int row0_ = u.pm * 256 + wr * 64 + fr, col0_ = u.pn * 256 + wc * 32 + 8 * fq;
+        u32x4 cur[2], nxt[2];
+#pragma unroll
+        for (int bj = 0; bj < 2; ++bj) { cur[bj] = *(const GAS u32x4*)(GATES + EPI_ROW(0) * 2048 + col0_ + bj * 128); nxt[bj] = cur[bj]; }
+#pragma unroll
+        for (int g = 0; g < 8; ++g) { const int ai = g >> 2, m = g & 3;
+            if (g < 7) {
+#pragma unroll
+                for (int bj = 0; bj < 2; ++bj) nxt[bj] = *(const GAS u32x4*)(GATES + EPI_ROW(g + 1) * 2048 + col0_ + bj * 128); }
+            asm volatile("" ::: "memory");
+#pragma unroll
+            for (int bj = 0; bj < 2; ++bj) { const f32x4 v0 = acc[ai][bj][m][0], v1 = acc[ai][bj][m][1]; float gt[8]; unpack8(cur[bj], gt); f32x4 o0, o1;
+#pragma unroll
+                for (int e = 0; e < 4; ++e) { o0[e] = v0[e] * gt[e]; o1[e] = v1[e] * gt[4 + e]; }
+                float* tp = TMP + EPI_ROW(g) * 1024 + col0_ + bj * 128; *(GAS f32x4*)tp = o0; *(GAS f32x4*)(tp + 4) = o1; }
+#pragma unroll
+            for (int bj = 0; bj < 2; ++bj) cur[bj] = nxt[bj]; }
     }
 };
 struct EpiM2 {
     static constexpr bool PERM = true, AFTER_DRAIN = false;
     const float* TMP; const bf16_t* GATES; bf16_t* MRG;
     __device__ __forceinline__ void operator()(const f32x4 (&acc)[2][2][4][2], const pg8::Unit& u, int wr, int wc, int, int) const { const int ln_ = fresh_lane(), fr = ln_ & 15, fq = ln_ >> 4;
-        EPI_WALK({ float gt[8]; unpack8(*(const u32x4*)(GATES + row * 2048 + 1024 + col), gt);
-            const f32x4 t0 = *(const f32x4*)(TMP + row * 1024 + col), t1 = *(const f32x4*)(TMP + row * 1024 + col + 4);
-            float o[8]; o[0] = t0[0] + v0[0] * gt[0]; o[1] = t0[1] + v0[1] * gt[1]; o[2] = t0[2] + v0[2] * gt[2]; o[3] = t0[3] + v0[3] * gt[3];
-            o[4] = t1[0] + v1[0] * gt[4]; o[5] = t1[1] + v1[1] * gt[5]; o[6] = t1[2] + v1[2] * gt[6]; o[7] = t1[3] + v1[3] * gt[7];
-            *(u32x4*)(MRG + row * 1024 + col) = pack8(o); })
+        const int row0_ = u.pm * 256 + wr * 64 + fr, col0_ = u.pn * 256 + wc * 32 + 8 * fq;
+        u32x4 cg_[2], ng_[2]; f32x4 ct_[2][2], nt_[2][2];
+#pragma unroll
+        for (int bj = 0; bj < 2; ++bj) { cg_[bj] = *(const GAS u32x4*)(GATES + EPI_ROW(0) * 2048 + 1024 + col0_ + bj * 128); const float* tp = TMP + EPI_ROW(0) * 1024 + col0_ + bj * 128; ct_[bj][0] = *(const GAS f32x4*)tp; ct_[bj][1] = *(const GAS f32x4*)(tp + 4);
+            ng_[bj] = cg_[bj]; nt_[bj][0] = ct_[bj][0]; nt_[bj][1] = ct_[bj][1]; }
+#pragma unroll
+        for (int g = 0; g < 8; ++g) { const int ai = g >> 2, m = g & 3;
+            if (g < 7) {
+#pragma unroll
+                for (int bj = 0; bj < 2; ++bj) { ng_[bj] = *(const GAS u32x4*)(GATES + EPI_ROW(g + 1) * 2048 + 1024 + col0_ + bj * 128); const float* tp = TMP + EPI_ROW(g + 1) * 1024 + col0_ + bj * 128; nt_[bj][0] = *(const GAS f32x4*)tp; nt_[bj][1] = *(const GAS f32x4*)(tp + 4); } }
+            asm volatile("" ::: "memory");
+#pragma unroll
+            for (int bj = 0; bj < 2; ++bj) { const f32x4 v0 = acc[ai][bj][m][0], v1 = acc[ai][bj][m][1]; float gt[8]; unpack8(cg_[bj], gt); float o[8];
+#pragma unroll
+                for (int e = 0; e < 4; ++e) { o[e] = ct_[bj][0][e] + v0[e] * gt[e]; o[4 + e] = ct_[bj][1][e] + v1[e] * gt[4 + e]; }
+                *(GAS u32x4*)(MRG + EPI_ROW(g) * 1024 + col0_ + bj * 128) = pack8(o); }
+#pragma unroll
+            for (int bj = 0; bj < 2; ++bj) { cg_[bj] = ng_[bj]; ct_[bj][0] = nt_[bj][0]; ct_[bj][1] = nt_[bj][1]; } }
     }
 };
 struct EpiF32 {
     static constexpr bool PERM = true, AFTER_DRAIN = false;
     float* O;
     __device__ __forceinline__ void operator()(const f32x4 (&acc)[2][2][4][2], const pg8::Unit& u, int wr, int wc, int, int) const { const int ln_ = fresh_lane(), fr = ln_ & 15, fq = ln_ >> 4;
-        EPI_WALK({ *(f32x4*)(O + row * 1024 + col) = v0; *(f32x4*)(O + row * 1024 + col + 4) = v1; })
+        EPI_WALK({ *(GAS f32x4*)(O + row * 1024 + col) = v0; *(GAS f32x4*)(O + row * 1024 + col + 4) = v1; })
     }
 };
 DI void transpose_item(const float* W, int K, int N, bf16_t* WT, int ldo, int row_off, LAS float* scr, int item, int lane) {
     const int nblk = N / 32, kb = item / nblk, nb = item % nblk, k0 = 64 * kb, n0 = 32 * nb;
 #pragma unroll 8
-    for (int i = 0; i < 32; ++i) { const int kk = 2 * i + (lane >> 5); scr[kk * 33 + (lane & 31)] = W[(size_t)(k0 + kk) * N + n0 + (lane & 31)]; }
+    for (int i = 0; i < 32; ++i) { const int kk = 2 * i + (lane >> 5); scr[kk * 33 + (lane & 31)] = ((const GAS float*)W)[(size_t)(k0 + kk) * N + n0 + (lane & 31)]; }
     asm volatile("s_waitcnt lgkmcnt(0)" ::: "memory");
     const int c = lane & 7;
 #pragma unroll
     for (int j = 0; j < 4; ++j) { const int n = (lane >> 3) + 8 * j; const LAS float* s = scr + (8 * c) * 33 + n;
         u32x4 o; o.x = cvt_pk_bf16(s[0 * 33], s[1 * 33]); o.y = cvt_pk_bf16(s[2 * 33], s[3 * 33]); o.z = cvt_pk_bf16(s[4 * 33], s[5 * 33]); o.w = cvt_pk_bf16(s[6 * 33], s[7 * 33]);
-        *(u32x4*)(WT + (size_t)(row_off + n0 + n) * ldo + k0 + 8 * c) = o; }
+        *(GAS u32x4*)(WT + (size_t)(row_off + n0 + n) * ldo + k0 + 8 * c) = o; }
     asm volatile("s_waitcnt lgkmcnt(0)" ::: "memory");
 }
 DI void mod_item(LAS unsigned char* lds, const float* c, const float* c_ctx, const float* w_ada, const float* b_ada, float* MOD, int item, int tid) {
     LAS float* sS = (LAS float*)lds;
     LAS float* sP = (LAS float*)(lds + 17 * 1024 * 4);
-    for (int i = tid; i < 17 * 1024; i += NTHR) { const float v = i < 16 * 1024 ? c[i] : c_ctx[i - 16 * 1024]; sS[i] = silu_f(v); }
+    for (int i = tid; i < 17 * 1024; i += NTHR) { const float v = i < 16 * 1024 ? ((const GAS float*)c)[i] : ((const GAS float*)c_ctx)[i - 16 * 1024]; sS[i] = silu_f(v); }
     __syncthreads();
     const int col = tid & 63, kseg = tid >> 6, n = item * 64 + col;
     float acc[17];
 #pragma unroll
     for (int r = 0; r < 17; ++r) acc[r] = 0.f;
-    for (int k = kseg * 128; k < kseg * 128 + 128; ++k) { const float w = w_ada[(size_t)k * 3072 + n];
+    for (int k = kseg * 128; k < kseg * 128 + 128; ++k) { const float w = ((const GAS float*)w_ada)[(size_t)k * 3072 + n];
 #pragma unroll
         for (int r = 0; r < 17; ++r) acc[r] += sS[r * 1024 + k] * w; }
 #pragma unroll
     for (int r = 0; r < 17; ++r) sP[(kseg * 17 + r) * 64 + col] = acc[r];
     __syncthreads();
-    for (int i = tid; i < 17 * 64; i += NTHR) { const int r = i >> 6, cc = i & 63; float s = b_ada[item * 64 + cc];
+    for (int i = tid; i < 17 * 64; i += NTHR) { const int r = i >> 6, cc = i & 63; float s = ((const GAS float*)b_ada)[item * 64 + cc];
 #pragma unroll
         for (int q = 0; q < 8; ++q) s += sP[(q * 17 + r) * 64 + cc];
-        MOD[r * 3072 + item * 64 + cc] = s; }
+        ((GAS float*)MOD)[r * 3072 + item * 64 + cc] = s; }
     __syncthreads();
 }
 DI void modnorm_row(const float* xrow, const float* npre, const float* mod, bf16_t* orow, int lane) {
     f32x4 v[4]; float ss = 0.f;
 #pragma unroll
-    for (int j = 0; j < 4; ++j) { v[j] = *(const f32x4*)(xrow + 4 * lane + 256 * j); ss += (v[j].x * v[j].x + v[j].y * v[j].y) + (v[j].z * v[j].z + v[j].w * v[j].w); }
+    for (int j = 0; j < 4; ++j) { v[j] = *(const GAS f32x4*)(xrow + 4 * lane + 256 * j); ss += (v[j].x * v[j].x + v[j].y * v[j].y) + (v[j].z * v[j].z + v[j].w * v[j].w); }
     const float rstd = rsqrtf(wave_sum(ss, lane) * (1.f / 1024.f) + EPS);
 #pragma unroll
-    for (int j = 0; j < 4; ++j) { const int c0 = 4 * lane + 256 * j; const f32x4 w = *(const f32x4*)(npre + c0), sh = *(const f32x4*)(mod + c0), sc = *(const f32x4*)(mod + 1024 + c0);
+    for (int j = 0; j < 4; ++j) { const int c0 = 4 * lane + 256 * j; const f32x4 w = *(const GAS f32x4*)(npre + c0), sh = *(const GAS f32x4*)(mod + c0), sc = *(const GAS f32x4*)(mod + 1024 + c0);
         f32x4 o;
 #pragma unroll
         for (int e = 0; e < 4; ++e) o[e] = v[j][e] * rstd * w[e] * (1.f + sc[e]) + sh[e];
-        u32x2 p; p.x = cvt_pk_bf16(o[0], o[1]); p.y = cvt_pk_bf16(o[2], o[3]); *(u32x2*)(orow + c0) = p; }
+        u32x2 p; p.x = cvt_pk_bf16(o[0], o[1]); p.y = cvt_pk_bf16(o[2], o[3]); *(GAS u32x2*)(orow + c0) = p; }
 }
 DI void final_row(float* yrow, const float* xrow, const float* npost, const float* gate, int lane) {
     f32x4 v[4]; float ss = 0.f;
 #pragma unroll
-    for (int j = 0; j < 4; ++j) { v[j] = *(const f32x4*)(yrow + 4 * lane + 256 * j); ss += (v[j].x * v[j].x + v[j].y * v[j].y) + (v[j].z * v[j].z + v[j].w * v[j].w); }
+    for (int j = 0; j < 4; ++j) { v[j] = *(const GAS f32x4*)(yrow + 4 * lane + 256 * j); ss += (v[j].x * v[j].x + v[j].y * v[j].y) + (v[j].z * v[j].z + v[j].w * v[j].w); }
     const float rstd = rsqrtf(wave_sum(ss, lane) * (1.f / 1024.f) + EPS);
 #pragma unroll
-    for (int j = 0; j < 4; ++j) { const int c0 = 4 * lane + 256 * j; const f32x4 w = *(const f32x4*)(npost + c0), g = *(const f32x4*)(gate + c0), x = *(const f32x4*)(xrow + c0);
+    for (int j = 0; j < 4; ++j) { const int c0 = 4 * lane + 256 * j; const f32x4 w = *(const GAS f32x4*)(npost + c0), g = *(const GAS f32x4*)(gate + c0), x = *(const GAS f32x4*)(xrow + c0);
         f32x4 o;
 #pragma unroll
         for (int e = 0; e < 4; ++e) o[e] = x[e] + g[e] * (v[j][e] * rstd * w[e]);
-        *(f32x4*)(yrow + c0) = o; }
+        *(GAS f32x4*)(yrow + c0) = o; }
 }
 DI void gnorm_item(bf16_t* yf, const bf16_t* yb, const bf16_t* szs, const float* w, int lane) {
-    float a[8], b[8], z[8], u[8]; unpack8(*(const u32x4*)(yf + lane * 8), a); unpack8(*(const u32x4*)(yb + lane * 8), b); unpack8(*(const u32x4*)(szs + lane * 8), z);
+    float a[8], b[8], z[8], u[8]; unpack8(*(const GAS u32x4*)(yf + lane * 8), a); unpack8(*(const GAS u32x4*)(yb + lane * 8), b); unpack8(*(const GAS u32x4*)(szs + lane * 8), z);
     float ss = 0.f;
 #pragma unroll
     for (int e = 0; e < 8; ++e) { u[e] = (a[e] + b[e]) * z[e]; ss += u[e] * u[e]; }
     const float r = rsqrtf(wave_sum(ss, lane) * (1.f / 512.f) + EPS);
-    const f32x4 w0 = *(const f32x4*)(w + lane * 8), w1 = *(const f32x4*)(w + lane * 8 + 4);
+    const f32x4 w0 = *(const GAS f32x4*)(w + lane * 8), w1 = *(const GAS f32x4*)(w + lane * 8 + 4);
     float o[8];
 #pragma unroll
     for (int e = 0; e < 4; ++e) { o[e] = u[e] * r * w0[e]; o[4 + e] = u[4 + e] * r * w1[e]; }
-    *(u32x4*)(yf + lane * 8) = pack8(o);
+    *(GAS u32x4*)(yf + lane * 8) = pack8(o);
 }
 
 constexpr int RS = 272;
@@ -362,12 +408,12 @@
     const int cp = lane & 31, th = lane >> 5, ch = hb * 64 + 2 * cp;
     float w0[4], w1[4];
 #pragma unroll
-    for (int k = 0; k < 4; ++k) { w0[k] = conv_w[k * 3072 + ch]; w1[k] = conv_w[k * 3072 + ch + 1]; }
-    const float b0 = conv_b[ch], b1 = conv_b[ch + 1];
+    for (int k = 0; k < 4; ++k) { w0[k] = ((const GAS float*)conv_w)[k * 3072 + ch]; w1[k] = ((const GAS float*)conv_w)[k * 3072 + ch + 1]; }
+    const float b0 = ((const GAS float*)conv_b)[ch], b1 = ((const GAS float*)conv_b)[ch + 1];
     const int t0 = c * 128 + th * 64 - 2;
     unsigned raw[67];
 #pragma unroll
-    for (int r = 0; r < 67; ++r) { const int t = t0 + r; raw[r] = 0u; if (t >= 0 && t < L) raw[r] = *(const unsigned*)(src + (size_t)t * 3072 + ch); }
+    for (int r = 0; r < 67; ++r) { const int t = t0 + r; raw[r] = 0u; if (t >= 0 && t < L) raw[r] = *(const GAS unsigned*)(src + (size_t)t * 3072 + ch); }
 #pragma unroll
     for (int blk = 0; blk < 8; ++blk) { float o0[8], o1[8];
 #pragma unroll
@@ -380,7 +426,7 @@
     asm volatile("s_waitcnt lgkmcnt(0)" ::: "memory");
 #pragma unroll
     for (int q = 0; q < 16; ++q) { const int row = q * 4 + (lane >> 4), cb = (lane & 15) * 16;
-        *(u32x4*)((char*)dst_tile + row * 256 + cb) = *(const LAS u32x4*)(wl + row * RS + cb); }
+        *(GAS u32x4*)((char*)dst_tile + row * 256 + cb) = *(const LAS u32x4*)(wl + row * RS + cb); }
     asm volatile("s_waitcnt lgkmcnt(0)" ::: "memory");
 }
 DI void conv_bc_item(LAS unsigned char* lds, const bf16_t* src, int L, int c, int g, bf16_t* bt_tile, bf16_t* cg_rows, bf16_t* gt_tile, const float* conv_w, const float* conv_b, int tid) {
@@ -390,13 +436,13 @@
         LAS unsigned char* sM = mat ? sC : sB;
         float w0[4], w1[4];
 #pragma unroll
-        for (int k = 0; k < 4; ++k) { w0[k] = conv_w[k * 3072 + ch]; w1[k] = conv_w[k * 3072 + ch + 1]; }
-        const float b0 = conv_b[ch], b1 = conv_b[ch + 1];
+        for (int k = 0; k < 4; ++k) { w0[k] = ((const GAS float*)conv_w)[k * 3072 + ch]; w1[k] = ((const GAS float*)conv_w)[k * 3072 + ch + 1]; }
+        const float b0 = ((const GAS float*)conv_b)[ch], b1 = ((const GAS float*)conv_b)[ch + 1];
         unsigned raw[4][11];
 #pragma unroll
         for (int ps = 0; ps < 4; ++ps)
 #pragma unroll
-            for (int r = 0; r < 11; ++r) { const int t = c * 128 + (ps * 4 + tq) * 8 - 2 + r; raw[ps][r] = 0u; if (t >= 0 && t < L) raw[ps][r] = *(const unsigned*)(src + (size_t)t * 3072 + ch); }
+            for (int r = 0; r < 11; ++r) { const int t = c * 128 + (ps * 4 + tq) * 8 - 2 + r; raw[ps][r] = 0u; if (t >= 0 && t < L) raw[ps][r] = *(const GAS unsigned*)(src + (size_t)t * 3072 + ch); }
 #pragma unroll
         for (int ps = 0; ps < 4; ++ps) { const int tk0 = (ps * 4 + tq) * 8; float o0[8], o1[8];
 #pragma unroll
@@ -405,12 +451,14 @@
                 for (int k = 0; k < 4; ++k) { s0 += w0[k] * bflo(raw[ps][u + k]); s1 += w1[k] * bfhi(raw[ps][u + k]); }
                 o0[u] = silu_f(s0); o1[u] = silu_f(s1);
                 *(LAS unsigned*)(sM + (tk0 + u) * RS + n2 * 2) = cvt_pk_bf16(o0[u], o1[u]); }
-            if (mat == 0) { *(u32x4*)(bt_tile + (size_t)n2 * 128 + tk0) = pack8(o0); *(u32x4*)(bt_tile + (size_t)(n2 + 1) * 128 + tk0) = pack8(o1); } }
+            if (mat == 0) { const int cb_ = ((tk0 >> 5) * 64 + ((tk0 >> 3) & 3) * 16) * 16;
+                *(GAS u32x4*)((char*)bt_tile + ((n2 >> 4) * 4096 + cb_ + (n2 & 15) * 16)) = pack8(o0); *(GAS u32x4*)((char*)bt_tile + (((n2 + 1) >> 4) * 4096 + cb_ + ((n2 + 1) & 15) * 16)) = pack8(o1); } }
     }
     __syncthreads();
-    if (cg_rows) { const int row = tid >> 2, cb = (tid & 3) * 64;
-#pragma unroll
-        for (int q = 0; q < 4; ++q) *(u32x4*)((char*)(cg_rows + (size_t)row * 512) + cb + q * 16) = *(const LAS u32x4*)(sC + row * RS + cb + q * 16); }
+    if (cg_rows) {
+#pragma unroll
+        for (int q = 0; q < 4; ++q) { const int f = tid + 512 * q, rb = f >> 8, ks = (f >> 6) & 3, ln = f & 63;
+            *(GAS u32x4*)((char*)cg_rows + f * 16) = *(const LAS u32x4*)(sC + (rb * 16 + (ln & 15)) * RS + (ks * 32 + (ln >> 4) * 8) * 2); } }
     if (gt_tile) { const int wid = tid >> 6, lane = tid & 63, fr = lane & 15, fq = lane >> 4;
         f32x4 acc[8];
 #pragma unroll
@@ -421,16 +469,17 @@
             for (int jb = 0; jb < 8; ++jb) { const bf16x8 bfr = *(const LAS bf16x8*)(sB + (jb * 16 + fr) * RS + (ks * 32 + fq * 8) * 2); acc[jb] = MFMA16(bfr, cf, acc[jb]); } }
 #pragma unroll
         for (int jb = 0; jb < 8; ++jb) { u32x2 p; p.x = cvt_pk_bf16(acc[jb][0], acc[jb][1]); p.y = cvt_pk_bf16(acc[jb][2], acc[jb][3]);
-            *(u32x2*)(gt_tile + (size_t)(16 * wid + fr) * 128 + jb * 16 + fq * 4) = p; } }
+            *(GAS u32x2*)((char*)gt_tile + ((wid * 4 + (jb >> 1)) * 1024 + (((jb & 1) * 2 + (fq >> 1)) * 16 + fr) * 16 + (fq & 1) * 8)) = p; } }
     __syncthreads();
 }
+constexpr float LOG2E = 1.4426950408889634f;
 DI void dt_item(LAS unsigned char* lds, const float* dtr, int L, int c, float* dtv, float* acs, size_t dir_stride, const float* dt_bias, const float* a_log, int tid) {
     LAS float* sTot = (LAS float*)lds;
     const int col = tid & 63, seg = tid >> 6, dir = col >> 5, h = col & 31;
-    const float bias = dt_bias[col], A = -__expf(a_log[col]);
+    const float bias = ((const GAS float*)dt_bias)[col], A = -__expf(((const GAS float*)a_log)[col]);
     float dtl[16], cs[16];
 #pragma unroll
-    for (int u = 0; u < 16; ++u) { const float x = dtr[(size_t)(c * 128 + seg * 16 + u) * 64 + col] + bias; dtl[u] = x > 20.f ? x : log1pf(expf(x)); }
+    for (int u = 0; u < 16; ++u) { const float x = ((const GAS float*)dtr)[(size_t)(c * 128 + seg * 16 + u) * 64 + col] + bias; dtl[u] = x > 20.f ? x : log1pf(expf(x)); }
     float run = 0.f;
     if (dir == 0) {
 #pragma unroll
@@ -446,8 +495,8 @@
     for (int s = 0; s < 8; ++s) { const float v = sTot[s * 64 + col]; if (dir == 0 ? (s < seg) : (s > seg)) off += v; }
     const size_t o = (size_t)dir * dir_stride + (size_t)h * L + c * 128 + seg * 16;
 #pragma unroll
-    for (int q = 0; q < 4; ++q) { *(f32x4*)(dtv + o + 4 * q) = (f32x4){dtl[4 * q], dtl[4 * q + 1], dtl[4 * q + 2], dtl[4 * q + 3]};
-        *(f32x4*)(acs + o + 4 * q) = (f32x4){cs[4 * q] + off, cs[4 * q + 1] + off, cs[4 * q + 2] + off, cs[4 * q + 3] + off}; }
+    for (int q = 0; q < 4; ++q) { *(GAS f32x4*)(dtv + o + 4 * q) = (f32x4){dtl[4 * q], dtl[4 * q + 1], dtl[4 * q + 2], dtl[4 * q + 3]};
+        *(GAS f32x4*)(acs + o + 4 * q) = (f32x4){(cs[4 * q] + off) * LOG2E, (cs[4 * q + 1] + off) * LOG2E, (cs[4 * q + 2] + off) * LOG2E, (cs[4 * q + 3] + off) * LOG2E}; }
     __syncthreads();
 }
 DI void pool_wave(LAS unsigned char* wl, const bf16_t* v, bf16_t* dd, int r, int gi, int cq, int lane) {
@@ -463,7 +512,7 @@
         for (int e = 0; e < 8; ++e) acc[q][e] = 0.f; }
     for (int rr = r_lo; rr < r_hi; ++rr) { u32x4 x[8];
 #pragma unroll
-        for (int q = 0; q < 8; ++q) x[q] = *(const u32x4*)(v + ((size_t)(rr * 64 + wq * 8 + q) * 1024 + ch));
+        for (int q = 0; q < 8; ++q) x[q] = *(const GAS u32x4*)(v + ((size_t)(rr * 64 + wq * 8 + q) * 1024 + ch));
 #pragma unroll
         for (int q = 0; q < 8; ++q) { float f[8]; unpack8(x[q], f);
 #pragma unroll
@@ -482,32 +531,35 @@
         const float inv_w = 1.f / (float)(w_hi - w_lo); float cv[8]; unpack8(ctr[q], cv); float o[8];
 #pragma unroll
         for (int e = 0; e < 4; ++e) { o[e] = s0[e] * inv_w - cv[e]; o[4 + e] = s1[e] * inv_w - cv[4 + e]; }
-        *(u32x4*)(dd + ((size_t)(r * 64 + w) * 1024 + ch)) = pack8(o);
+        *(GAS u32x4*)(dd + ((size_t)(r * 64 + w) * 1024 + ch)) = pack8(o);
         if (q < 7) { const int wa = w + 1 + hi, ws_ = w - lo;
             if (wa < 64) { const LAS float* p = sV + wa * 68 + c8 * 8; s0 += *(const LAS f32x4*)p; s1 += *(const LAS f32x4*)(p + 4); }
             if (ws_ >= 0) { const LAS float* p = sV + ws_ * 68 + c8 * 8; s0 -= *(const LAS f32x4*)p; s1 -= *(const LAS f32x4*)(p + 4); } } }
     asm volatile("s_waitcnt lgkmcnt(0)" ::: "memory");
 }
+#define LDS_BARRIER() do { asm volatile("s_waitcnt lgkmcnt(0)" ::: "memory"); __builtin_amdgcn_s_barrier(); asm volatile("" ::: "memory"); } while (0)
 DI void ssd_phase(LAS unsigned char* lds, const unsigned char* ws, const float* d_skip_p, int b0, int vcu, int G, int tid_in) {
     int tid_l = tid_in; asm volatile("" : "+v"(tid_l));
     const int tid = tid_l, wid = __builtin_amdgcn_readfirstlane(tid >> 6), lane = tid & 63, fr = lane & 15, fq = lane >> 4;
     constexpr int TILE = 64 * RS, OFF_HB = 2 * TILE, OFF_SC = 4 * TILE;
     const unsigned lb = (unsigned)(size_t)lds;
-    unsigned a_frag = lb + fr * RS + fq * 16, a_f = lb + OFF_SC + fq * 32, a_xw = lb + (tid >> 3) * RS + (tid & 7) * 32, a_hw = lb + OFF_HB + fr * RS + wid * 32 + fq * 8, a_sw = lb + OFF_SC + tid * 4,
-             a_ai = lb + OFF_SC + 512 + (wid * 16 + fr) * 4;
-    asm volatile("" : "+v"(a_frag), "+v"(a_f), "+v"(a_xw), "+v"(a_hw), "+v"(a_sw), "+v"(a_ai));
-    unsigned ln_bt = (wid * 16 + fr) * 256 + fq * 16, ln_cg = (wid * 16 + fr) * 1024 + fq * 16, ln_xt = tid * 32, ln_da = tid * 4, ln_y = (wid * 16 + fr) * 4096 + fq * 8;
-    asm volatile("" : "+v"(ln_bt), "+v"(ln_cg), "+v"(ln_xt), "+v"(ln_da), "+v"(ln_y));
+    unsigned a_frag = lb + fr * RS + fq * 16, a_f = lb + OFF_SC + fq * 32, a_xw = lb + (tid >> 3) * RS + (tid & 7) * 32, a_hw = lb + OFF_HB + fr * RS + wid * 32 + fq * 8,
+             a_ai = lb + OFF_SC + 512 + (wid * 16 + fr) * 4, a_sc = lb + OFF_SC;
+    asm volatile("" : "+v"(a_frag), "+v"(a_f), "+v"(a_xw), "+v"(a_hw), "+v"(a_ai), "+v"(a_sc));
+    unsigned ln_bt = wid * 4096 + lane * 16, ln_xt = tid * 32;
+    asm volatile("" : "+v"(ln_bt), "+v"(ln_xt));
+#define LN_DA() ({ unsigned t_ = ln_xt; asm volatile("" : "+v"(t_)); t_ >> 3; })
+#define LN_Y() ({ unsigned t_ = ln_bt; asm volatile("" : "+v"(t_)); ((t_ >> 12) << 16) | (((t_ >> 4) & 15u) << 12) | (((t_ >> 8) & 3u) << 3); })
 #define XTF(q, pb, ks) (*(const LAS bf16x8*)(a_frag + ((q) * TILE + (pb) * 16 * RS + (ks) * 64)))
 #define HBF(q, pb, ks) (*(const LAS bf16x8*)(a_frag + (OFF_HB + (q) * TILE + (pb) * 16 * RS + (ks) * 64)))
-#define SCV(q, arr, ks, half) (*(const LAS f32x4*)(a_f + ((q) * 1536 + (arr) * 512 + (ks) * 128 + (half) * 16)))
+#define SCV(q, arr, ks, half) (*(const LAS f32x4*)(a_f + ((q) * 2048 + (arr) * 512 + (ks) * 128 + (half) * 16)))
     for (int pair = vcu; pair < NB * 32; pair += G) {
         const int hh = pair & 7, g = (pair >> 3) & 3, bl = pair >> 5, h = g * 8 + hh, bg = b0 + bl;
-        const float dsk = d_skip_p[h];
+        const float dsk = ((const GAS float*)d_skip_p)[h];
         f32x4 accH[2][4];
-        u32x4 xt0[2], xt1[2]; bf16x8 bt[2][4], gt[2][4], cgf[2][4]; float r_dt[2], r_acs[2], r_alast[2];
-#pragma unroll
-        for (int q = 0; q < 2; ++q) { xt0[q] = (u32x4){0u, 0u, 0u, 0u}; xt1[q] = xt0[q]; r_dt[q] = 0.f; r_acs[q] = 0.f; r_alast[q] = 0.f;
+        u32x4 xt0[2], xt1[2]; bf16x8 bt[2][4], gt[2][4], cgf[2][4]; float r_dt[2], r_acs[2], r_alast[2], r_ref[2];
+#pragma unroll
+        for (int q = 0; q < 2; ++q) { xt0[q] = (u32x4){0u, 0u, 0u, 0u}; xt1[q] = xt0[q]; r_dt[q] = 0.f; r_acs[q] = 0.f; r_alast[q] = 0.f; r_ref[q] = 0.f;
 #pragma unroll
             for (int k = 0; k < 4; ++k) { accH[q][k] = (f32x4){0.f, 0.f, 0.f, 0.f}; bt[q][k] = (bf16x8){0, 0, 0, 0, 0, 0, 0, 0}; gt[q][k] = bt[q][k]; cgf[q][k] = bt[q][k]; } }
 #define UNI(v_) asm volatile("" : "+s"(v_))
@@ -515,17 +567,17 @@
         if (s__ < 2) { const int cc = q == 0 ? s__ : 1 - s__; xo = (unsigned)WS_CXT + (unsigned)((bg * 2 + cc) * 2048 + h * 64) * 256u; const unsigned o = ((unsigned)((q * 16 + bg) * 32 + h) * 256u + cc * 128) * 4u; dof = (unsigned)WS_CDTV + o; aof = (unsigned)WS_CACS + o; } \
         else { const int c_ = q == 0 ? s__ - 2 : 33 - s__; xo = (unsigned)WS_XT + (unsigned)((bl * 32 + c_) * 2048 + h * 64) * 256u; const unsigned o = ((unsigned)((q * NB + bl) * 32 + h) * 4096u + c_ * 128) * 4u; dof = (unsigned)WS_DTV + o; aof = (unsigned)WS_ACS + o; } \
         UNI(xo); UNI(dof); UNI(aof); const unsigned char* xp = ws + xo; const unsigned char* dp = ws + dof; const unsigned char* ap = ws + aof; \
-        xt0[q] = *(const u32x4*)(xp + ln_xt); xt1[q] = *(const u32x4*)(xp + ln_xt + 16); \
-        if (tid < 128) { r_dt[q] = *(const float*)(dp + ln_da); r_acs[q] = *(const float*)(ap + ln_da); } r_alast[q] = *(const float*)(ap + (q == 0 ? 127 * 4 : 0)); } while (0)
+        xt0[q] = *(const GAS u32x4*)(xp + ln_xt); xt1[q] = *(const GAS u32x4*)(xp + ln_xt + 16); \
+        if (tid < 128) { const unsigned ln_da = LN_DA(); r_dt[q] = *(const GAS float*)(dp + ln_da); r_acs[q] = *(const GAS float*)(ap + ln_da); r_ref[q] = *(const GAS float*)(ap + (q == 0 ? (ln_da | 124u) : (ln_da & ~124u))); } r_alast[q] = *(const GAS float*)(ap + (q == 0 ? 127 * 4 : 0)); } while (0)
 #define SSD_LOAD_BT(q, s_) do { const int s__ = (s_); unsigned bo; \
         if (s__ < 2) { const int cc = q == 0 ? s__ : 1 - s__; bo = (unsigned)WS_CBT + (unsigned)((bg * 2 + cc) * 512 + g * 128) * 256u; } \
         else { const int c_ = q == 0 ? s__ - 2 : 33 - s__; bo = (unsigned)WS_BT + (unsigned)((bl * 32 + c_) * 512 + g * 128) * 256u; } \
         UNI(bo); const unsigned char* bp = ws + bo; \
-        _Pragma("unroll") for (int ks = 0; ks < 4; ++ks) bt[q][ks] = *(const bf16x8*)(bp + ln_bt + ks * 64); } while (0)
+        _Pragma("unroll") for (int ks = 0; ks < 4; ++ks) bt[q][ks] = *(const GAS bf16x8*)(bp + ln_bt + ks * 1024); } while (0)
 #define SSD_LOAD_GT_CG(q, s_) do { const int c_ = q == 0 ? (s_) - 2 : 33 - (s_); \
-        unsigned go = (unsigned)WS_GT + (unsigned)(((bl * 32 + c_) * 4 + g) * 128) * 256u, co = (unsigned)WS_CG + (unsigned)(bl * 4096 + c_ * 128) * 1024u + g * 256; \
+        unsigned go = (unsigned)WS_GT + (unsigned)(((bl * 32 + c_) * 4 + g) * 128) * 256u, co = (unsigned)WS_CG + (unsigned)(((bl * 32 + c_) * 4 + g) * 128) * 256u; \
         UNI(go); UNI(co); const unsigned char* gp = ws + go; const unsigned char* cp_ = ws + co; \
-        _Pragma("unroll") for (int ks = 0; ks < 4; ++ks) { gt[q][ks] = *(const bf16x8*)(gp + ln_bt + ks * 64); cgf[q][ks] = *(const bf16x8*)(cp_ + ln_cg + ks * 64); } } while (0)
+        _Pragma("unroll") for (int ks = 0; ks < 4; ++ks) { gt[q][ks] = *(const GAS bf16x8*)(gp + ln_bt + ks * 1024); cgf[q][ks] = *(const GAS bf16x8*)(cp_ + ln_bt + ks * 1024); } } while (0)
         SSD_LOAD_XT_DA(0, 0); SSD_LOAD_XT_DA(1, 0); SSD_LOAD_BT(0, 0); SSD_LOAD_BT(1, 0);
         for (int s = 0; s < 34; ++s) {
             float alast[2];
@@ -536,9 +588,10 @@
                 for (int pb = 0; pb < 4; ++pb) { u32x2 pk; pk.x = cvt_pk_bf16(accH[q][pb][0], accH[q][pb][1]); pk.y = cvt_pk_bf16(accH[q][pb][2], accH[q][pb][3]);
                     *(LAS u32x2*)(a_hw + (q * TILE + pb * 16 * RS)) = pk; }
                 alast[q] = r_alast[q];
-                if (tid < 128) { *(LAS float*)(a_sw + q * 1536) = r_dt[q]; *(LAS float*)(a_sw + (q * 1536 + 512)) = r_acs[q]; *(LAS float*)(a_sw + (q * 1536 + 1024)) = r_dt[q] * __expf(alast[q] - r_acs[q]); }
+                if (tid < 128) { const unsigned a_sw = a_sc + LN_DA(); *(LAS float*)(a_sw + q * 2048) = r_dt[q]; *(LAS float*)(a_sw + (q * 2048 + 512)) = r_acs[q]; *(LAS float*)(a_sw + (q * 2048 + 1024)) = r_dt[q] * __builtin_amdgcn_exp2f(alast[q] - r_acs[q]);
+                    *(LAS float*)(a_sw + (q * 2048 + 1536)) = r_dt[q] * __builtin_amdgcn_exp2f(r_ref[q] - r_acs[q]); }
             }
-            __syncthreads();
+            LDS_BARRIER();
             if (s + 1 < 34) { SSD_LOAD_XT_DA(0, s + 1); SSD_LOAD_XT_DA(1, s + 1); }
             if (s >= 2) {
 #pragma unroll
@@ -548,26 +601,35 @@
 #pragma unroll
                 for (int pb = 0; pb < 4; ++pb) accD[pb] = (f32x4){0.f, 0.f, 0.f, 0.f};
                 int i_l = wid * 16 + fr; asm volatile("" : "+v"(i_l)); const int i = i_l;
-                const float acs_i = *(const LAS float*)(a_ai + q * 1536);
-                const float ei = __expf(acs_i);
-#pragma unroll
-                for (int ks = 0; ks < 4; ++ks) { float cv[8]; unpack8(__builtin_bit_cast(u32x4, cgf[q][ks]), cv);
-#pragma unroll
-                    for (int e = 0; e < 8; ++e) cv[e] *= ei;
-                    const bf16x8 cs = __builtin_bit_cast(bf16x8, pack8(cv));
-#pragma unroll
-                    for (int pb = 0; pb < 4; ++pb) { const bf16x8 a = HBF(q, pb, ks); accD[pb] = MFMA16(a, cs, accD[pb]); } }
+                const float acs_i = *(const LAS float*)(a_ai + q * 2048);
+                const float ei = __builtin_amdgcn_exp2f(acs_i);
+#pragma unroll
+                for (int ks = 0; ks < 4; ++ks)
+#pragma unroll
+                    for (int pb = 0; pb < 4; ++pb) { const bf16x8 a = HBF(q, pb, ks); accD[pb] = MFMA16(a, cgf[q][ks], accD[pb]); }
+#pragma unroll
+                for (int pb = 0; pb < 4; ++pb) accD[pb] *= ei;
+                const int ksd = wid >> 1;
 #pragma unroll
                 for (int ks = 0; ks < 4; ++ks) {
-                    const bool need = q == 0 ? (ks <= (wid >> 1)) : (ks >= (wid >> 1));
-                    if (need) {
+                    if (q == 0 ? (ks < ksd) : (ks > ksd)) {
+                        const float R = *(const LAS float*)(a_sc + (q * 2048 + 512 + (q == 0 ? 32 * ks + 31 : 32 * ks) * 4));
+                        const float rowf = __builtin_amdgcn_exp2f(acs_i - R);
+                        const f32x4 c0 = SCV(q, 3, ks, 0), c1 = SCV(q, 3, ks, 1);
+                        float gv[8]; unpack8(__builtin_bit_cast(u32x4, gt[q][ks]), gv); float mv[8];
+#pragma unroll
+                        for (int e = 0; e < 4; ++e) { mv[e] = gv[e] * (c0[e] * rowf); mv[4 + e] = gv[4 + e] * (c1[e] * rowf); }
+                        const bf16x8 mf = __builtin_bit_cast(bf16x8, pack8(mv));
+#pragma unroll
+                        for (int pb = 0; pb < 4; ++pb) { const bf16x8 a = XTF(q, pb, ks); accD[pb] = MFMA16(a, mf, accD[pb]); }
+                    } else if (ks == ksd) {
                         const int j0 = ks * 32 + fq * 8;
                         const f32x4 a0 = SCV(q, 1, ks, 0), a1 = SCV(q, 1, ks, 1), d0 = SCV(q, 0, ks, 0), d1 = SCV(q, 0, ks, 1);
                         float gv[8]; unpack8(__builtin_bit_cast(u32x4, gt[q][ks]), gv); float mv[8];
 #pragma unroll
                         for (int e = 0; e < 8; ++e) { const int j = j0 + e; const float aj = e < 4 ? a0[e & 3] : a1[e & 3], dj = e < 4 ? d0[e & 3] : d1[e & 3];
                             const bool valid = q == 0 ? (j <= i) : (j >= i);
-                            float val = gv[e] * __expf(acs_i - aj) * dj; if (q == 0 && j == i) val += dsk;
+                            float val = gv[e] * __builtin_amdgcn_exp2f(acs_i - aj) * dj; if (q == 0 && j == i) val += dsk;
                             mv[e] = valid ? val : 0.f; }
                         const bf16x8 mf = __builtin_bit_cast(bf16x8, pack8(mv));
 #pragma unroll
@@ -575,16 +637,16 @@
                     }
                 }
                 unsigned yo = (unsigned)(q == 0 ? WS_YF : WS_YB) + ((unsigned)(bl * 4096 + c_ * 128) * 2048u + h * 64) * 2u; UNI(yo);
-                unsigned char* yrow = (unsigned char*)ws + yo + ln_y;
+                unsigned char* yrow = (unsigned char*)ws + yo + LN_Y();
 #pragma unroll
                 for (int pb = 0; pb < 4; ++pb) { u32x2 pk; pk.x = cvt_pk_bf16(accD[pb][0], accD[pb][1]); pk.y = cvt_pk_bf16(accD[pb][2], accD[pb][3]);
-                    *(u32x2*)(yrow + pb * 32) = pk; }
+                    *(GAS u32x2*)(yrow + pb * 32) = pk; }
                 if (s + 1 < 34) SSD_LOAD_GT_CG(q, s + 1);
               }
             } else if (s + 1 >= 2) { SSD_LOAD_GT_CG(0, s + 1); SSD_LOAD_GT_CG(1, s + 1); }
 #pragma unroll
             for (int q = 0; q < 2; ++q) {
-                const float dec = __expf(alast[q]);
+                const float dec = __builtin_amdgcn_exp2f(alast[q]);
 #pragma unroll
                 for (int pb = 0; pb < 4; ++pb) accH[q][pb] *= dec;
 #pragma unroll
@@ -598,12 +660,14 @@
                     for (int pb = 0; pb < 4; ++pb) { const bf16x8 xf = XTF(q, pb, ks); accH[q][pb] = MFMA16(bw, xf, accH[q][pb]); } }
                 if (s + 1 < 34) SSD_LOAD_BT(q, s + 1);
             }
-            __syncthreads();
+            LDS_BARRIER();
         }
 #undef SSD_LOAD_XT_DA
 #undef SSD_LOAD_BT
 #undef SSD_LOAD_GT_CG
 #undef UNI
+#undef LN_DA
+#undef LN_Y
 #undef XTF
 #undef HBF
 #undef SCV
@@ -683,6 +747,11 @@
 static_assert(sizeof(Args) == 23 * 8 + 8, "Args has no padding");
 
 
+#if defined(__HIP_DEVICE_COMPILE__)
+#define ASSUME_GLOBAL(p_) __builtin_assume(!__builtin_amdgcn_is_shared(p_) && !__builtin_amdgcn_is_private(p_))
+#else
+#define ASSUME_GLOBAL(p_) ((void)0)
+#endif
 #define IN_(k) (args.in[k])
 #define x_in IN_(0)
 #define c_in IN_(1)
@@ -741,19 +810,22 @@
     extern __shared__ __attribute__((aligned(16))) unsigned char lds_raw[];
     cg::grid_group grid = cg::this_grid();
     LAS unsigned char* lds = (LAS unsigned char*)lds_raw;
+#pragma unroll
+    for (int k_ = 0; k_ < 21; ++k_) ASSUME_GLOBAL(args.in[k_]);
+    ASSUME_GLOBAL(args.out);
     grid.sync();
     { volatile LAS unsigned* st0 = (volatile LAS unsigned*)(lds + LDS_BYTES - 64); if (threadIdx.x < 16) st0[threadIdx.x] = 0u; }
     __syncthreads();
-    const XcdBarrier bar = xcd_barrier_post((unsigned*)(args.ws + WS_BAR), (volatile LAS unsigned*)(lds + LDS_BYTES - 64));
+    const XcdBarrier bar = xcd_barrier_post((unsigned*)(GAS unsigned*)(args.ws + WS_BAR), (volatile LAS unsigned*)(lds + LDS_BYTES - 64));
     const int G = gridDim.x, bx = blockIdx.x, NGW = G * 8, wave_k = __builtin_amdgcn_readfirstlane((int)threadIdx.x >> 6);
     const int lo = args.ph_lo, hi = args.ph_hi;
     int ph = 0;
 #ifndef PROBE_MASK
 #define PROBE_MASK 0
 #endif
-#define PHASE_BEGIN(id_) if (lo <= ph && ph < hi) { for (int rep_ = 0; rep_ <= ((PROBE_MASK >> (id_)) & 1); ++rep_) { int tid_l = wave_k * 64 + fresh_lane(); asm volatile("" : "+v"(tid_l)); const int tid = tid_l, lane = tid & 63, wave = wave_k; \
+#define PHASE_BEGIN(id_) if (lo <= ph && ph < hi) { for (int rep_ = 0; rep_ <= ((PROBE_MASK >> (id_)) & 1); ++rep_) { if (rep_) __syncthreads(); int tid_l = wave_k * 64 + fresh_lane(); asm volatile("" : "+v"(tid_l)); const int tid = tid_l, lane = tid & 63, wave = wave_k; \
         int vcu_l = (G % 8 == 0) ? (bx % 8) * (G / 8) + bx / 8 : bx; asm volatile("" : "+s"(vcu_l)); const int vcu = vcu_l, gw = vcu * 8 + wave; (void)tid; (void)lane; (void)gw; \
-        unsigned char* ws_l = args.ws; asm volatile("" : "+s"(ws_l));
+        unsigned char* ws_l = args.ws; asm volatile("" : "+s"(ws_l)); ASSUME_GLOBAL(ws_l);
 #define PHASE_END } } ++ph; if (lo < ph && ph < hi) xcd_barrier(bar, wave_k == 0 && fresh_lane() == 0);
 
     PHASE_BEGIN(0)
@@ -795,7 +867,7 @@
                     dt_item(lds, CDT + (size_t)b * CTXL * 64, CTXL, cc, CDTV + (size_t)b * 32 * CTXL, CACS + (size_t)b * 32 * CTXL, (size_t)16 * 32 * CTXL, dt_bias, a_log, tid); }
             }
             for (int it = vcu; it < NB * 32 * 4; it += G) { const int g = it & 3, cc = (it >> 2) & 31, b = it >> 7;
-                conv_bc_item(lds, XBC + (size_t)b * SEQ * 3072, SEQ, cc, g, BT + ((size_t)((b * 32 + cc) * 512 + g * 128)) * 128, CG + ((size_t)(b * SEQ + cc * 128)) * 512 + g * 128,
+                conv_bc_item(lds, XBC + (size_t)b * SEQ * 3072, SEQ, cc, g, BT + ((size_t)((b * 32 + cc) * 512 + g * 128)) * 128, CG + ((size_t)(((b * 32 + cc) * 4 + g) * 128)) * 128,
                              GT + ((size_t)(((b * 32 + cc) * 4 + g) * 128)) * 128, conv_w, conv_b, tid); }
             for (int it = vcu; it < NB * 32; it += G) { const int cc = it & 31, b = it >> 5;
                 dt_item(lds, DTR + (size_t)b * SEQ * 64, SEQ, cc, DTV + (size_t)b * 32 * SEQ, ACS + (size_t)b * 32 * SEQ, (size_t)NB * 32 * SEQ, dt_bias, a_log, tid); }
```

Result: faster. 3.524 ms (-4.3%).
